# Optimization experiments

Measured on AMD Instinct MI355X. Metric: run time of the kernel, lower is better.

Reference implementation:

```python
"""One inference step (2 trunk layers) of a hybrid causal decoder, run for a prompt group and a sample group sharing one set of weights.

Layer l: x += 0.5*SwiGLU_a(RMSNorm(x)); x += Mixer_l(RMSNorm(x)); x += 0.5*SwiGLU_b(RMSNorm(x)).
  even l: one combined input projection -> [sliding-window GQA with sinks + T5 relative bias | multi-scale causal pooling]
          -> concat -> one output projection.
  odd l : chunked gMLP spatial gating unit (128-position causal chunks, 4 head groups).
Final RMSNorm.

Inputs:
  x_prompt    (BATCH, SEQ, D_MODEL)            positions 0..SEQ-1
  x_sample    (DEC_BATCH, DEC_SEQ, D_MODEL)    positions PAST_LEN..PAST_LEN+DEC_SEQ-1
  state_win_k (N_EVEN, DEC_BATCH, WINDOW, N_KV_A, HEAD_DIM)  last WINDOW keys (positions PAST_LEN-WINDOW..PAST_LEN-1)
  state_win_v (N_EVEN, DEC_BATCH, WINDOW, N_KV_A, HEAD_DIM)  last WINDOW values
  state_pool  (N_EVEN, DEC_BATCH, POOL_BUF, POOL_WIDTH)      last POOL_BUF pooling-mixer input rows
  weights (see setup_inputs)
Outputs (tuple):
  y_prompt          (BATCH, SEQ, D_MODEL)
  y_sample          (DEC_BATCH, DEC_SEQ, D_MODEL)
  new_win_k_prompt  (N_EVEN, BATCH, WINDOW, N_KV_A, HEAD_DIM)
  new_win_v_prompt  (N_EVEN, BATCH, WINDOW, N_KV_A, HEAD_DIM)
  new_pool_prompt   (N_EVEN, BATCH, POOL_BUF, POOL_WIDTH)
  new_win_k_sample  (N_EVEN, DEC_BATCH, WINDOW, N_KV_A, HEAD_DIM)
  new_win_v_sample  (N_EVEN, DEC_BATCH, WINDOW, N_KV_A, HEAD_DIM)
  new_pool_sample   (N_EVEN, DEC_BATCH, POOL_BUF, POOL_WIDTH)
  new_sgu_v_sample  (N_ODD, DEC_BATCH, DEC_SEQ, SGU_WIDTH)   v rows opening the new 128-chunk
"""
import math
import jax, jax.numpy as jnp
from jax import lax


D_MODEL = 1024
BATCH = 8
SEQ = 2048
DEPTH = 2
DEC_BATCH = 128
DEC_SEQ = 4
PAST_LEN = 16384

N_HEADS_A = 8
N_KV_A = 2
HEAD_DIM = 64
GQA_GROUP = N_HEADS_A // N_KV_A
WINDOW = 128
ATTN_WIDTH = N_HEADS_A * HEAD_DIM
KV_WIDTH = N_KV_A * HEAD_DIM
N_BUCKETS = 32
MAX_DISTANCE = 128
POOL_WINDOWS = (2, 4, 8, 16)
N_POOL_GROUPS = len(POOL_WINDOWS)
POOL_GROUP = 128
POOL_WIDTH = N_POOL_GROUPS * POOL_GROUP
POOL_BUF = max(POOL_WINDOWS) - 1
IN_EVEN = ATTN_WIDTH + 2 * KV_WIDTH + POOL_WIDTH
CHUNK = 128
SGU_WIDTH = 1024
SGU_GROUPS = 4
SGU_GROUP_W = SGU_WIDTH // SGU_GROUPS
D_FF = 2816
N_EVEN = (DEPTH + 1) // 2
N_ODD = DEPTH // 2
EPS = 1e-6
NEG = -1e30


def rmsnorm(x, g):
    xf = x.astype(jnp.float32)
    y = xf * lax.rsqrt(jnp.mean(xf * xf, axis=-1, keepdims=True) + EPS)
    return (y * g.astype(jnp.float32)).astype(x.dtype)


def macaron_half(x, g, wg, wu, wd):
    h = rmsnorm(x, g)
    return x + 0.5 * ((jax.nn.silu(h @ wg) * (h @ wu)) @ wd)


def t5_bucket(dist):
    n = jnp.maximum(dist, 0)
    max_exact = N_BUCKETS // 2
    nf = jnp.maximum(n, 1).astype(jnp.float32)
    large = max_exact + (jnp.log(nf / max_exact) / math.log(MAX_DISTANCE / max_exact)
                         * (N_BUCKETS - max_exact)).astype(jnp.int32)
    large = jnp.minimum(large, N_BUCKETS - 1)
    return jnp.where(n < max_exact, n, large)


def band_attention(q, k, v, dist, valid, sink, rel_bias):
    B, N, Q = q.shape[:3]
    S = k.shape[2]
    qg = q.reshape(B, N, Q, N_KV_A, GQA_GROUP, HEAD_DIM)
    logits = jnp.einsum('bnqkgd,bnskd->bnkgqs', qg, k).astype(jnp.float32) * (HEAD_DIM ** -0.5)
    bias = rel_bias[t5_bucket(dist)].astype(jnp.float32)
    bias = bias.transpose(2, 0, 1).reshape(N_KV_A, GQA_GROUP, Q, S)
    logits = jnp.where(valid[None, :, None, None], logits + bias, NEG)
    s = sink.astype(jnp.float32).reshape(N_KV_A, GQA_GROUP, 1, 1)
    m = jnp.maximum(jnp.max(logits, axis=-1, keepdims=True), s)
    p = jnp.exp(logits - m)
    p = p / (jnp.sum(p, axis=-1, keepdims=True) + jnp.exp(s - m))
    out = jnp.einsum('bnkgqs,bnskd->bnqkgd', p.astype(v.dtype), v)
    return out.reshape(B, N, Q, ATTN_WIDTH)


def attn_prompt(q, k, v, sink, rel_bias):
    B, S = q.shape[:2]
    nb = S // WINDOW
    qb = q.reshape(B, nb, WINDOW, N_HEADS_A, HEAD_DIM)

    def band(t):
        tp = jnp.concatenate([jnp.zeros_like(t[:, :WINDOW]), t], axis=1)
        tp = tp.reshape(B, nb + 1, WINDOW, N_KV_A, HEAD_DIM)
        return jnp.concatenate([tp[:, :-1], tp[:, 1:]], axis=2)

    kb, vb = band(k), band(v)
    qi = jnp.arange(WINDOW)[:, None] + WINDOW
    kj = jnp.arange(2 * WINDOW)[None, :]
    dist = qi - kj
    blk = jnp.arange(nb)[:, None, None]
    valid = (dist >= 0) & (dist < WINDOW) & (blk * WINDOW + kj - WINDOW >= 0)
    out = band_attention(qb, kb, vb, dist, valid, sink, rel_bias)
    return out.reshape(B, S, ATTN_WIDTH)


def attn_sample(q, k, v, buf_k, buf_v, sink, rel_bias):
    B, T = q.shape[:2]
    kk = jnp.concatenate([buf_k.astype(k.dtype), k], axis=1)
    vv = jnp.concatenate([buf_v.astype(v.dtype), v], axis=1)
    dist = (WINDOW + jnp.arange(T))[:, None] - jnp.arange(WINDOW + T)[None, :]
    valid = ((dist >= 0) & (dist < WINDOW))[None]
    out = band_attention(q[:, None], kk[:, None], vv[:, None], dist, valid, sink, rel_bias)
    return out.reshape(B, T, ATTN_WIDTH), kk[:, -WINDOW:], vv[:, -WINDOW:]


def pool_mix(u, ctx, pos0, w_pool, scale):
    B, T = u.shape[:2]
    z = jnp.concatenate([ctx.astype(u.dtype), u], axis=1)
    zf = z.astype(jnp.float32)
    cs = jnp.concatenate([jnp.zeros_like(zf[:, :1]), jnp.cumsum(zf, axis=1)], axis=1)
    end = cs[:, POOL_BUF + 1:]
    pos = pos0 + jnp.arange(T)
    means = []
    for g, w in enumerate(POOL_WINDOWS):
        sl = slice(g * POOL_GROUP, (g + 1) * POOL_GROUP)
        start = cs[:, POOL_BUF + 1 - w: POOL_BUF + 1 - w + T, sl]
        cnt = jnp.minimum(pos + 1, w).astype(jnp.float32)[None, :, None]
        means.append((end[..., sl] - start) / cnt)
    d = jnp.concatenate(means, axis=-1) - zf[:, POOL_BUF:]
    d = d.astype(u.dtype).reshape(B, T, N_POOL_GROUPS, POOL_GROUP)
    y = jnp.einsum('btgc,gcd->btgd', d, w_pool).reshape(B, T, POOL_WIDTH)
    return y * scale, z[:, -POOL_BUF:]


def even_mixer(h, prompt, buf_k, buf_v, buf_pool, w_in, w_out, sink, rel_bias, w_pool, pool_scale):
    B, T = h.shape[:2]
    proj = h @ w_in
    q, k, v, up = jnp.split(proj, [ATTN_WIDTH, ATTN_WIDTH + KV_WIDTH, ATTN_WIDTH + 2 * KV_WIDTH], axis=-1)
    q = q.reshape(B, T, N_HEADS_A, HEAD_DIM)
    k = k.reshape(B, T, N_KV_A, HEAD_DIM)
    v = v.reshape(B, T, N_KV_A, HEAD_DIM)
    if prompt:
        a = attn_prompt(q, k, v, sink, rel_bias)
        nk, nv = k[:, -WINDOW:], v[:, -WINDOW:]
        p, npool = pool_mix(up, jnp.zeros((B, POOL_BUF, POOL_WIDTH), up.dtype), 0, w_pool, pool_scale)
    else:
        a, nk, nv = attn_sample(q, k, v, buf_k, buf_v, sink, rel_bias)
        p, npool = pool_mix(up, buf_pool, PAST_LEN, w_pool, pool_scale)
    y = jnp.concatenate([a, p], axis=-1) @ w_out
    return y, nk, nv, npool


def odd_mixer(h, w_in, g_v, w_s, b_s, w_out):
    B, T = h.shape[:2]
    uv = jax.nn.gelu(h @ w_in)
    u, v = jnp.split(uv, 2, axis=-1)
    v = rmsnorm(v, g_v)
    L = min(T, CHUNK)
    nc = T // L
    vc = v.reshape(B, nc, L, SGU_GROUPS, SGU_GROUP_W)
    w = jnp.tril(w_s[:, :L, :L])
    mixed = jnp.einsum('gts,bnsgc->bntgc', w, vc) + b_s[:, :L].T[:, :, None]
    y = (u * mixed.reshape(B, T, SGU_WIDTH)) @ w_out
    return y, v


def setup_inputs(seed: int = 0) -> dict:
    key = jax.random.key(seed)
    ks = jax.random.split(key, 21)

    def nrm(k, shape, s):
        return jax.random.normal(k, shape, jnp.float32) * s

    return {
        'x_prompt': nrm(ks[0], (BATCH, SEQ, D_MODEL), 1.0),
        'x_sample': nrm(ks[1], (DEC_BATCH, DEC_SEQ, D_MODEL), 1.0),
        'state_win_k': nrm(ks[2], (N_EVEN, DEC_BATCH, WINDOW, N_KV_A, HEAD_DIM), 1.0),
        'state_win_v': nrm(ks[3], (N_EVEN, DEC_BATCH, WINDOW, N_KV_A, HEAD_DIM), 1.0),
        'state_pool': nrm(ks[4], (N_EVEN, DEC_BATCH, POOL_BUF, POOL_WIDTH), 1.0),
        'rel_bias': nrm(ks[5], (N_BUCKETS, N_HEADS_A), 0.5),
        'norm_gains': 1.0 + nrm(ks[6], (DEPTH, 3, D_MODEL), 0.05),
        'final_gain': 1.0 + nrm(ks[7], (D_MODEL,), 0.05),
        'ffn_gate': nrm(ks[8], (DEPTH, 2, D_MODEL, D_FF), D_MODEL ** -0.5),
        'ffn_up': nrm(ks[9], (DEPTH, 2, D_MODEL, D_FF), D_MODEL ** -0.5),
        'ffn_down': nrm(ks[10], (DEPTH, 2, D_FF, D_MODEL), D_FF ** -0.5),
        'w_in_even': nrm(ks[11], (N_EVEN, D_MODEL, IN_EVEN), D_MODEL ** -0.5),
        'w_out_even': nrm(ks[12], (N_EVEN, ATTN_WIDTH + POOL_WIDTH, D_MODEL), (ATTN_WIDTH + POOL_WIDTH) ** -0.5),
        'attn_sinks': nrm(ks[13], (N_EVEN, N_HEADS_A), 1.0),
        'w_pool': nrm(ks[14], (N_EVEN, N_POOL_GROUPS, POOL_GROUP, POOL_GROUP), POOL_GROUP ** -0.5),
        'pool_scale': 1.0 + nrm(ks[15], (N_EVEN, POOL_WIDTH), 0.1),
        'w_in_odd': nrm(ks[16], (N_ODD, D_MODEL, 2 * SGU_WIDTH), D_MODEL ** -0.5),
        'sgu_norm': 1.0 + nrm(ks[17], (N_ODD, SGU_WIDTH), 0.05),
        'w_spatial': nrm(ks[18], (N_ODD, SGU_GROUPS, CHUNK, CHUNK), CHUNK ** -0.5),
        'b_spatial': 1.0 + nrm(ks[19], (N_ODD, SGU_GROUPS, CHUNK), 0.1),
        'w_out_odd': nrm(ks[20], (N_ODD, SGU_WIDTH, D_MODEL), SGU_WIDTH ** -0.5),
    }


def reference(x_prompt, x_sample, state_win_k, state_win_v, state_pool, rel_bias, norm_gains, final_gain,
              ffn_gate, ffn_up, ffn_down, w_in_even, w_out_even, attn_sinks, w_pool, pool_scale,
              w_in_odd, sgu_norm, w_spatial, b_spatial, w_out_odd):
    xp, xs = x_prompt, x_sample
    kp_l, vp_l, pp_l, ks_l, vs_l, ps_l, sv_l = [], [], [], [], [], [], []
    for l in range(DEPTH):
        fa = (norm_gains[l, 0], ffn_gate[l, 0], ffn_up[l, 0], ffn_down[l, 0])
        fb = (norm_gains[l, 2], ffn_gate[l, 1], ffn_up[l, 1], ffn_down[l, 1])
        xp, xs = macaron_half(xp, *fa), macaron_half(xs, *fa)
        hp, hs = rmsnorm(xp, norm_gains[l, 1]), rmsnorm(xs, norm_gains[l, 1])
        if l % 2 == 0:
            e = l // 2
            wts = (w_in_even[e], w_out_even[e], attn_sinks[e], rel_bias, w_pool[e], pool_scale[e])
            yp, kp, vp, pp = even_mixer(hp, True, None, None, None, *wts)
            ys, k_s, v_s, p_s = even_mixer(hs, False, state_win_k[e], state_win_v[e], state_pool[e], *wts)
            kp_l.append(kp); vp_l.append(vp); pp_l.append(pp)
            ks_l.append(k_s); vs_l.append(v_s); ps_l.append(p_s)
        else:
            o = l // 2
            wts = (w_in_odd[o], sgu_norm[o], w_spatial[o], b_spatial[o], w_out_odd[o])
            yp, _ = odd_mixer(hp, *wts)
            ys, sv = odd_mixer(hs, *wts)
            sv_l.append(sv)
        xp, xs = xp + yp, xs + ys
        xp, xs = macaron_half(xp, *fb), macaron_half(xs, *fb)
    y_prompt = rmsnorm(xp, final_gain)
    y_sample = rmsnorm(xs, final_gain)
    new_win_k_prompt = jnp.stack(kp_l)
    new_win_v_prompt = jnp.stack(vp_l)
    new_pool_prompt = jnp.stack(pp_l)
    new_win_k_sample = jnp.stack(ks_l)
    new_win_v_sample = jnp.stack(vs_l)
    new_pool_sample = jnp.stack(ps_l)
    new_sgu_v_sample = jnp.stack(sv_l)
    return (y_prompt, y_sample, new_win_k_prompt, new_win_v_prompt, new_pool_prompt,
            new_win_k_sample, new_win_v_sample, new_pool_sample, new_sgu_v_sample)
```

## Files before the change

### kernel.hip

```cpp
#include <hip/hip_runtime.h>
#include <cstdio>
#include <cstdint>

#define LAS __attribute__((address_space(3)))
#define GAS __attribute__((address_space(1)))
#define DI __device__ __forceinline__
typedef unsigned short bf16_t;
typedef short bf16x8 __attribute__((ext_vector_type(8)));
typedef float f32x4 __attribute__((ext_vector_type(4)));
typedef float f32x2 __attribute__((ext_vector_type(2)));
typedef float f32x16 __attribute__((ext_vector_type(16)));
typedef unsigned u32x4 __attribute__((ext_vector_type(4)));
typedef unsigned u32x2 __attribute__((ext_vector_type(2)));
typedef __bf16 bf16x2_t __attribute__((ext_vector_type(2)));

#ifndef PHM
#define PHM 0xffff
#endif
#ifndef MK_PER_PHASE
#define MK_PER_PHASE 0
#endif

constexpr int DM = 1024, NBATCH = 8, SEQ = 2048, DBATCH = 128, DSEQ = 4;
constexpr int MP = NBATCH * SEQ, MS = DBATCH * DSEQ, MROWS = MP + MS;
constexpr int FF = 2816, NGU = 2 * FF, NIN0 = 1280, NIN1 = 2048;
constexpr float EPS = 1e-6f, NEGV = -1e30f, LOG2E = 1.4426950408889634f;

constexpr size_t WS_CTL = 0, CTL_BYTES = 1u << 20;
constexpr size_t SZ_WGU = (size_t)NGU * DM * 2, SZ_WD = (size_t)DM * FF * 2;
constexpr size_t WS_WGU = CTL_BYTES;
constexpr size_t WS_WD = WS_WGU + 4 * SZ_WGU;
constexpr size_t WS_WIN0 = WS_WD + 4 * SZ_WD;
constexpr size_t WS_WOUT0 = WS_WIN0 + (size_t)NIN0 * DM * 2;
constexpr size_t WS_WIN1 = WS_WOUT0 + (size_t)DM * DM * 2;
constexpr size_t WS_WOUT1 = WS_WIN1 + (size_t)NIN1 * DM * 2;
constexpr size_t WS_WPT = WS_WOUT1 + (size_t)DM * DM * 2;
constexpr size_t WS_WST = WS_WPT + 4 * 128 * 128 * 2;
constexpr size_t WS_BIAS = WS_WST + 4 * 128 * 128 * 2;
constexpr size_t SZ_SSP = (size_t)16 * MROWS * 4;
constexpr size_t WS_SSP = WS_BIAS + 8 * 128 * 4;
constexpr size_t WS_XB = WS_SSP + 8 * SZ_SSP;
constexpr size_t WS_ACT = WS_XB + (size_t)MROWS * DM * 2;
constexpr size_t WS_END = WS_ACT + (size_t)MROWS * FF * 2;
constexpr size_t WS_Q = WS_ACT, WS_K = WS_Q + (size_t)MROWS * 512 * 2, WS_V = WS_K + (size_t)MROWS * 128 * 2, WS_UP = WS_V + (size_t)MROWS * 128 * 2, WS_CAT = WS_UP + (size_t)MROWS * 512 * 2;
constexpr size_t WS_U = WS_ACT, WS_V1 = WS_U + (size_t)MROWS * 1024 * 2;
static_assert(WS_CAT + (size_t)MROWS * 1024 * 2 <= WS_END && WS_V1 + (size_t)MROWS * 1024 * 2 <= WS_END && WS_END <= 268435456, "d_ws map");

constexpr size_t O_Y = 0, O_KP = (size_t)MROWS * DM, O_VP = O_KP + 8 * 128 * 128, O_PP = O_VP + 8 * 128 * 128, O_KS = O_PP + 8 * 15 * 512,
                 O_VS = O_KS + (size_t)128 * 128 * 128, O_PS = O_VS + (size_t)128 * 128 * 128, O_SV = O_PS + (size_t)128 * 15 * 512, O_END = O_SV + (size_t)128 * 4 * 1024;

constexpr int CW_BAR = 4096, CW_FIN = 7680;
constexpr int GRID = 256;
constexpr int RING_BYTES = 131072, MISC_OFF = RING_BYTES, RS_OFF = RING_BYTES + 1024, LDS_BYTES = 147456;

DI unsigned pk2(float lo, float hi) { f32x2 v = {lo, hi}; bf16x2_t b = __builtin_convertvector(v, bf16x2_t); return __builtin_bit_cast(unsigned, b); }
DI float bflo(unsigned w) { return __uint_as_float(w << 16); }
DI float bfhi(unsigned w) { return __uint_as_float(w & 0xffff0000u); }
DI float bf2f(bf16_t b) { return __uint_as_float((unsigned)b << 16); }
DI bf16_t f2bf(float f) { return (bf16_t)(pk2(f, 0.f) & 0xffffu); }
DI void st4_wt(float* p, float v) { asm volatile("global_store_dword %0, %1, off sc1\n\ts_nop 1" :: "v"(p), "v"(v) : "memory"); }
DI void wait_count(unsigned* c, unsigned need) {
    for (unsigned sp = 0; __hip_atomic_load(c, __ATOMIC_RELAXED, __HIP_MEMORY_SCOPE_AGENT) < need && sp < (1u << 18); ++sp) __builtin_amdgcn_s_sleep(2);
    __builtin_amdgcn_fence(__ATOMIC_ACQUIRE, "agent");
    asm volatile("s_waitcnt vmcnt(0)" ::: "memory");
}
DI float fexp(float x) { return __builtin_amdgcn_exp2f(x * LOG2E); }
DI float wave_sum(float v) {
#pragma unroll
    for (int o = 1; o < 64; o <<= 1) v += __shfl_xor(v, o);
    return v;
}

namespace pg8 {
constexpr int BM = 256, BK = 64, HALF = 128, HTB = HALF * BK * 2, STAGE_BYTES = 8 * HTB, NXCD = 8, WGM = 8;
__host__ __device__ __forceinline__ int lds_byte(int r, int c) { const int st = (r >> 4) * 2 + (c >> 5), rr = r & 15, cc = c & 31, ob = rr * 64 + cc * 2; return st * 1024 + (ob ^ (((ob >> 9) & 1) << 5)); }
__host__ __device__ __forceinline__ void stage_rc(int b, int& R, int& C) { const int st = b / 1024, sb = b % 1024, swz = sb ^ (((sb >> 9) & 1) << 5); R = (st >> 1) * 16 + swz / 64; C = (st & 1) * 32 + (swz % 64) / 2; }
__host__ __device__ __forceinline__ int perm32(int rho) { const int n = rho >> 4, i = rho & 15; return 8 * (i >> 2) + 4 * n + (i & 3); }

struct Unit { int pm, pn; };
struct Gemm { const bf16_t* A; const bf16_t* Bt; int M, N, K; };

struct Order {
    int nM, nN, nwg, G, c;
    const float* ssp; LAS float* rs;
    DI void init(int M, int N, int G_, int c_) { nM = M / BM; nN = N / BM; nwg = nM * nN; G = G_; c = c_; }
    DI bool next(int i, Unit& u) const {
        const long L = (long)i * G + c; if (L >= nwg) return false;
        int wgid = (int)L; { const int q = nwg / NXCD, r = nwg % NXCD, xcd = wgid % NXCD, off = wgid / NXCD; wgid = (xcd < r ? xcd * (q + 1) : r * (q + 1) + (xcd - r) * q) + off; }
        const int nig = WGM * nN, gid = wgid / nig, fm = gid * WGM, gsz = (nM - fm) < WGM ? (nM - fm) : WGM;
        u.pm = fm + ((wgid % nig) % gsz); u.pn = (wgid % nig) / gsz; return true;
    }
    DI void rs_all(int tid) const {
        if (ssp) { const int row = tid >> 1, half = tid & 1; float s[6];
            float pv[6][8];
#pragma unroll
            for (int i = 0; i < 6; ++i) { Unit u; if (!next(i, u)) next(0, u); const float* p = ssp + (size_t)(8 * half) * MROWS + u.pm * BM + row;
#pragma unroll
                for (int k = 0; k < 8; ++k) pv[i][k] = p[(size_t)k * MROWS]; }
#pragma unroll
            for (int i = 0; i < 6; ++i) s[i] = ((pv[i][0] + pv[i][1]) + (pv[i][2] + pv[i][3])) + ((pv[i][4] + pv[i][5]) + (pv[i][6] + pv[i][7]));
#pragma unroll
            for (int i = 0; i < 6; ++i) { float t = s[i]; t += __shfl_xor(t, 1); if (!half) rs[i * 256 + row] = rsqrtf(t * (1.0f / DM) + EPS); } }
    }
    DI void a_ready(const Unit& u, int slot, int tid) const {
        if (ssp) {
            const int row = tid >> 1, half = tid & 1;
            const float* p = ssp + (size_t)(8 * half) * MROWS + u.pm * BM + row;
            float s = 0.f;
#pragma unroll
            for (int k = 0; k < 8; ++k) s += p[(size_t)k * MROWS];
            s += __shfl_xor(s, 1);
            if (!half) rs[slot * 256 + row] = rsqrtf(s * (1.0f / DM) + EPS);
        }
    }
};

constexpr int STRIP_OFF = RS_OFF + 6 * 1024;
static_assert(STRIP_OFF + 8192 <= LDS_BYTES && STRIP_OFF % 16 == 0, "strip ring LDS map");
template <class Epi, class Sched, bool ALIGN_EPI, bool SP2, bool STRIP = false>
DI void gemm_phase(LAS unsigned char* lds, const Gemm g, const Sched& S, const Epi& E, const int tid) {
    const int wid = __builtin_amdgcn_readfirstlane(tid >> 6), lane = tid & 63, wr = wid >> 2, wc = wid & 3, fr = lane & 15, fq = lane >> 4;
    const int K = g.K, nt = K / BK;
    unsigned voffA[2], voffB[2];
#pragma unroll
    for (int i = 0; i < 2; ++i) { int R, C; stage_rc(tid * 16 + i * 8192, R, C); const int Rb = (R & ~31) + perm32(R & 31);
        voffA[i] = (unsigned)(R * K + C) * 2u; voffB[i] = (unsigned)(Rb * K + C) * 2u; }
    const size_t kstep = (size_t)(BK * 2);
    const size_t hstep = (size_t)HALF * K * 2;
    const size_t tstep = 2 * hstep;
    const unsigned ldsw = (unsigned)wid * 1024u;
    const int aoff = lds_byte(wr * 64 + fr, fq * 8), boff = lds_byte(wc * 32 + fr, fq * 8) + 4 * HTB;
#define PG8_SA(b, h) (((b) * 2 + (h)) * HTB)
#define PG8_SB(b, h) ((4 + (b) * 2 + (h)) * HTB)
#define PG8_STAGE(bufoff, gbase, voff) do { _Pragma("unroll") for (int _i = 0; _i < 2; ++_i) { \
        asm volatile("s_mov_b32 m0, %1\n\ts_nop 0\n\tglobal_load_lds_dwordx4 %0, %2" \
                     :: "v"((voff)[_i]), "s"((unsigned)(size_t)(lds + (bufoff) + ldsw + _i * 8192)), "s"((const char*)(gbase)) : "memory"); } } while (0)
#define PG8_LDA(dst, b, h) do { _Pragma("unroll") for (int m = 0; m < 4; ++m) _Pragma("unroll") for (int k = 0; k < 2; ++k) dst[m][k] = *(const LAS bf16x8*)(lds + PG8_SA(b, h) + aoff + m * 2048 + k * 1024); } while (0)
#define PG8_LDB(dst, b, h) do { _Pragma("unroll") for (int n = 0; n < 2; ++n) _Pragma("unroll") for (int k = 0; k < 2; ++k) dst[n][k] = *(const LAS bf16x8*)(lds + (PG8_SB(b, h) - 4 * HTB) + boff + n * 2048 + k * 1024); } while (0)
#define PG8_MMA(ai, bj, At, Bt) do { __builtin_amdgcn_s_setprio(1); _Pragma("unroll") for (int m = 0; m < 4; ++m) _Pragma("unroll") for (int n = 0; n < 2; ++n) _Pragma("unroll") for (int k = 0; k < 2; ++k) \
        acc[ai][bj][m][n] = __builtin_amdgcn_mfma_f32_16x16x32_bf16(Bt[n][k], At[m][k], acc[ai][bj][m][n], 0, 0, 0); __builtin_amdgcn_s_setprio(0); } while (0)
#define PG8_WAIT_V(n) asm volatile("s_waitcnt vmcnt(" #n ")" ::: "memory")
#define PG8_WAIT_L(n) asm volatile("s_waitcnt lgkmcnt(" #n ")" ::: "memory")
#define PG8_WAIT_L0 do { __builtin_amdgcn_s_waitcnt(0xC07F); asm volatile("" ::: "memory"); } while (0)
#define PG8_BAR __builtin_amdgcn_s_barrier()
#define PG8_SCHED __builtin_amdgcn_sched_barrier(0)
    Unit cur, nxt; int ui = 0;
    if (!S.next(0, cur)) return;
    f32x4 acc[2][2][4][2];
#pragma unroll
    for (int a = 0; a < 2; ++a)
#pragma unroll
        for (int b = 0; b < 2; ++b)
#pragma unroll
            for (int m = 0; m < 4; ++m)
#pragma unroll
                for (int n = 0; n < 2; ++n) acc[a][b][m][n] = (f32x4){0.f, 0.f, 0.f, 0.f};
    bf16x8 At[4][2], B0[2][2], B1[2][2];
    const char* cA = (const char*)g.A + (size_t)cur.pm * tstep; const char* cB = (const char*)g.Bt + (size_t)cur.pn * tstep;
    f32x4 accS[2] = {{0.f, 0.f, 0.f, 0.f}, {0.f, 0.f, 0.f, 0.f}}; bf16x8 As; int sp = 0; const char* sA = nullptr;
    const int shi = (wid >> 1) & 1;
#define PG8_SSTG(stg, gsrc) asm volatile("s_mov_b32 m0, %1\n\ts_nop 0\n\tglobal_load_lds_dwordx4 %0, %2" :: "v"(voffA[0]), "s"((unsigned)(size_t)(lds + STRIP_OFF + ((stg) + shi) * 2048 + (wid & 1) * 1024)), \
        "s"((gsrc) + (size_t)shi * kstep - (size_t)((wid >> 1) * 16) * K * 2) : "memory")
#define PG8_LDS(stg, k) As = *(const LAS bf16x8*)(lds + STRIP_OFF + (stg) * 2048 + (aoff - wr * 8192) + (k) * 1024)
#define PG8_SMMA(k) do { __builtin_amdgcn_s_setprio(1); if (cur.pm & 1) { _Pragma("unroll") for (int n = 0; n < 2; ++n) accS[n] = __builtin_amdgcn_mfma_f32_16x16x32_bf16(B1[n][k], As, accS[n], 0, 0, 0); } \
        else { _Pragma("unroll") for (int n = 0; n < 2; ++n) accS[n] = __builtin_amdgcn_mfma_f32_16x16x32_bf16(B0[n][k], As, accS[n], 0, 0, 0); } __builtin_amdgcn_s_setprio(0); } while (0)
    if constexpr (STRIP) {
        sA = (const char*)g.A + ((size_t)MP + (size_t)(cur.pm >> 1) * 16) * K * 2;
        PG8_SSTG(0, sA); }
    if constexpr (SP2) {
        PG8_STAGE(PG8_SB(0, 0), cB, voffB); PG8_STAGE(PG8_SB(0, 1), cB + hstep, voffB); PG8_STAGE(PG8_SA(0, 0), cA, voffA); PG8_STAGE(PG8_SA(0, 1), cA + hstep, voffA);
        S.rs_all(tid);
        if (wr == 1) PG8_BAR;
        PG8_WAIT_V(2); PG8_BAR;
        PG8_STAGE(PG8_SB(1, 0), cB + kstep, voffB); PG8_STAGE(PG8_SA(1, 0), cA + kstep, voffA); PG8_STAGE(PG8_SB(1, 1), cB + hstep + kstep, voffB);
        PG8_WAIT_V(6); PG8_BAR;
    } else {
        S.a_ready(cur, 0, tid);
        PG8_STAGE(PG8_SB(0, 0), cB, voffB); PG8_STAGE(PG8_SA(0, 0), cA, voffA); PG8_STAGE(PG8_SB(0, 1), cB + hstep, voffB); PG8_STAGE(PG8_SA(0, 1), cA + hstep, voffA);
        if (wr == 1) PG8_BAR;
        PG8_WAIT_V(4); PG8_BAR;
        PG8_STAGE(PG8_SB(1, 0), cB + kstep, voffB); PG8_STAGE(PG8_SA(1, 0), cA + kstep, voffA); PG8_STAGE(PG8_SB(1, 1), cB + hstep + kstep, voffB);
        PG8_WAIT_V(6); PG8_BAR;
    }
    for (;;) {
        const bool has_next = S.next(ui + 1, nxt);
        const char* nA = has_next ? (const char*)g.A + (size_t)nxt.pm * tstep : cA; const char* nB = has_next ? (const char*)g.Bt + (size_t)nxt.pn * tstep : cB;
        const char* nsA = (STRIP && has_next) ? (const char*)g.A + ((size_t)MP + (size_t)(nxt.pm >> 1) * 16) * K * 2 : sA;
        for (int t = 0; t < nt; t += 2) {
            const bool last = (t == nt - 2);
            const char* a1 = cA + (size_t)(t + 1) * kstep;
            const char* a2 = last ? nA : cA + (size_t)(t + 2) * kstep; const char* b2 = last ? nB : cB + (size_t)(t + 2) * kstep;
            const char* a3 = a2 + kstep; const char* b3 = b2 + kstep;
            if constexpr (SP2 && STRIP) {
            const char* s2 = last ? nsA : sA + (size_t)(t + 2) * kstep;
            PG8_LDB(B0, 0, 0); PG8_LDB(B1, 0, 1); PG8_SCHED; PG8_LDA(At, 0, 0); if (wr == 0) PG8_LDS(2 * sp, 0); PG8_STAGE(PG8_SA(1, 1), a1 + hstep, voffA);
            PG8_WAIT_V(8); PG8_WAIT_L0; PG8_BAR; PG8_MMA(0, 0, At, B0); PG8_MMA(0, 1, At, B1); if (wr == 0) PG8_SMMA(0); PG8_BAR; PG8_SCHED;
            PG8_LDA(At, 0, 1); if (wr == 0) PG8_LDS(2 * sp, 1); PG8_SSTG(2 * (sp ^ 1), s2); PG8_STAGE(PG8_SB(0, 0), b2, voffB); PG8_STAGE(PG8_SB(0, 1), b2 + hstep, voffB); PG8_STAGE(PG8_SA(0, 0), a2, voffA);
            PG8_WAIT_V(9); PG8_WAIT_L0; PG8_BAR; PG8_MMA(1, 0, At, B0); PG8_MMA(1, 1, At, B1); if (wr == 0) PG8_SMMA(1); PG8_BAR; PG8_SCHED;
            PG8_LDB(B0, 1, 0); PG8_LDB(B1, 1, 1); PG8_SCHED; PG8_LDA(At, 1, 0); if (wr == 0) PG8_LDS(2 * sp + 1, 0); PG8_STAGE(PG8_SA(0, 1), a2 + hstep, voffA);
            PG8_WAIT_V(9); PG8_WAIT_L0; PG8_BAR; PG8_MMA(0, 0, At, B0); PG8_MMA(0, 1, At, B1); if (wr == 0) PG8_SMMA(0); PG8_BAR; PG8_SCHED;
            PG8_LDA(At, 1, 1); if (wr == 0) PG8_LDS(2 * sp + 1, 1); PG8_STAGE(PG8_SB(1, 0), b3, voffB); PG8_STAGE(PG8_SB(1, 1), b3 + hstep, voffB); PG8_STAGE(PG8_SA(1, 0), a3, voffA);
            PG8_WAIT_V(8); PG8_WAIT_L0; PG8_BAR; PG8_MMA(1, 0, At, B0); PG8_MMA(1, 1, At, B1); if (wr == 0) PG8_SMMA(1); PG8_BAR; PG8_SCHED;
            sp ^= 1;
            } else if constexpr (SP2) {
            PG8_LDB(B0, 0, 0); PG8_LDB(B1, 0, 1); PG8_SCHED; PG8_LDA(At, 0, 0); PG8_STAGE(PG8_SA(1, 1), a1 + hstep, voffA);
            PG8_WAIT_V(8); PG8_WAIT_L0; PG8_BAR; PG8_MMA(0, 0, At, B0); PG8_MMA(0, 1, At, B1); PG8_BAR; PG8_SCHED;
            PG8_LDA(At, 0, 1); PG8_STAGE(PG8_SB(0, 0), b2, voffB); PG8_STAGE(PG8_SB(0, 1), b2 + hstep, voffB); PG8_STAGE(PG8_SA(0, 0), a2, voffA);
            PG8_WAIT_V(8); PG8_WAIT_L0; PG8_BAR; PG8_MMA(1, 0, At, B0); PG8_MMA(1, 1, At, B1); PG8_BAR; PG8_SCHED;
            PG8_LDB(B0, 1, 0); PG8_LDB(B1, 1, 1); PG8_SCHED; PG8_LDA(At, 1, 0); PG8_STAGE(PG8_SA(0, 1), a2 + hstep, voffA);
            PG8_WAIT_V(8); PG8_WAIT_L0; PG8_BAR; PG8_MMA(0, 0, At, B0); PG8_MMA(0, 1, At, B1); PG8_BAR; PG8_SCHED;
            PG8_LDA(At, 1, 1); PG8_STAGE(PG8_SB(1, 0), b3, voffB); PG8_STAGE(PG8_SB(1, 1), b3 + hstep, voffB); PG8_STAGE(PG8_SA(1, 0), a3, voffA);
            PG8_WAIT_V(8); PG8_WAIT_L0; PG8_BAR; PG8_MMA(1, 0, At, B0); PG8_MMA(1, 1, At, B1); PG8_BAR; PG8_SCHED;
            } else {
            PG8_LDB(B0, 0, 0); PG8_SCHED; PG8_LDA(At, 0, 0); PG8_STAGE(PG8_SA(1, 1), a1 + hstep, voffA);
            PG8_WAIT_L(8); PG8_BAR; PG8_WAIT_L(0); PG8_MMA(0, 0, At, B0); PG8_BAR; PG8_SCHED;
            PG8_LDB(B1, 0, 1); PG8_STAGE(PG8_SB(0, 0), b2, voffB);
            PG8_BAR; PG8_WAIT_L(0); PG8_MMA(0, 1, At, B1); PG8_BAR;
            PG8_LDA(At, 0, 1); PG8_STAGE(PG8_SA(0, 0), a2, voffA);
            PG8_BAR; PG8_WAIT_L(0); PG8_MMA(1, 0, At, B0); PG8_BAR; PG8_SCHED;
            PG8_STAGE(PG8_SB(0, 1), b2 + hstep, voffB);
            PG8_WAIT_V(6); PG8_BAR; PG8_MMA(1, 1, At, B1); PG8_BAR;
            PG8_LDB(B0, 1, 0); PG8_SCHED; PG8_LDA(At, 1, 0); PG8_STAGE(PG8_SA(0, 1), a2 + hstep, voffA);
            PG8_WAIT_L(8); PG8_BAR; PG8_WAIT_L(0); PG8_MMA(0, 0, At, B0); PG8_BAR; PG8_SCHED;
            PG8_LDB(B1, 1, 1); PG8_STAGE(PG8_SB(1, 0), b3, voffB);
            PG8_BAR; PG8_WAIT_L(0); PG8_MMA(0, 1, At, B1); PG8_BAR;
            PG8_LDA(At, 1, 1); PG8_STAGE(PG8_SA(1, 0), a3, voffA);
            PG8_BAR; PG8_WAIT_L(0); PG8_MMA(1, 0, At, B0); PG8_BAR; PG8_SCHED;
            PG8_STAGE(PG8_SB(1, 1), b3 + hstep, voffB);
            PG8_WAIT_V(6); PG8_BAR; PG8_MMA(1, 1, At, B1); PG8_BAR;
            }
        }
        if constexpr (ALIGN_EPI) { if (wr == 0) PG8_BAR; }
        if constexpr (STRIP) { E.strip(accS, cur, (LAS float*)(lds + RS_OFF), wr, wc, fr, fq); accS[0] = accS[1] = (f32x4){0.f, 0.f, 0.f, 0.f}; sA = nsA; }
        E(acc, cur, (const LAS float*)(S.rs + ui * 256), wr, wc, fr, fq);
        if (!has_next) break;
#pragma unroll
        for (int a = 0; a < 2; ++a)
#pragma unroll
            for (int b = 0; b < 2; ++b)
#pragma unroll
                for (int m = 0; m < 4; ++m)
#pragma unroll
                    for (int n = 0; n < 2; ++n) acc[a][b][m][n] = (f32x4){0.f, 0.f, 0.f, 0.f};
        cur = nxt; cA = nA; cB = nB; ++ui;
        if constexpr (ALIGN_EPI) { if (wr == 1) PG8_BAR; }
    }
    PG8_WAIT_V(0);
    if constexpr (!ALIGN_EPI) { if (wr == 0) PG8_BAR; }
    PG8_BAR;
#undef PG8_SA
#undef PG8_SB
#undef PG8_STAGE
#undef PG8_SSTG
#undef PG8_LDS
#undef PG8_SMMA
#undef PG8_LDA
#undef PG8_LDB
#undef PG8_MMA
#undef PG8_WAIT_V
#undef PG8_WAIT_L
#undef PG8_WAIT_L0
#undef PG8_BAR
#undef PG8_SCHED
}
}
using pg8::Unit;

struct EpiSwiGLU {
    bf16_t* O;
    DI void operator()(f32x4 (&acc)[2][2][4][2], const Unit& u, const LAS float* rs, int wr, int wc, int fr, int fq) const {
        const int col0 = u.pn * 128 + wc * 32 + 8 * fq;
#pragma unroll
        for (int ai = 0; ai < 2; ++ai)
#pragma unroll
            for (int m = 0; m < 4; ++m) {
                const int rl = ai * 128 + wr * 64 + m * 16 + fr; const float r = rs[rl], rn = -r * LOG2E, rr = r * r;
                f32x2 o[4];
#pragma unroll
                for (int n = 0; n < 2; ++n)
#pragma unroll
                    for (int h = 0; h < 2; ++h) {
                        const f32x2 g = {acc[ai][0][m][n][2 * h], acc[ai][0][m][n][2 * h + 1]}, uu = {acc[ai][1][m][n][2 * h], acc[ai][1][m][n][2 * h + 1]};
                        const f32x2 w = g * rn;
                        const f32x2 d = (f32x2){__builtin_amdgcn_exp2f(w.x), __builtin_amdgcn_exp2f(w.y)} + 1.0f;
                        const f32x2 sg = (f32x2){__builtin_amdgcn_rcpf(d.x), __builtin_amdgcn_rcpf(d.y)} * rr;
                        o[n * 2 + h] = (g * uu) * sg; }
                u32x4 w; w.x = pk2(o[0].x, o[0].y); w.y = pk2(o[1].x, o[1].y); w.z = pk2(o[2].x, o[2].y); w.w = pk2(o[3].x, o[3].y);
                *(u32x4*)(O + (size_t)(u.pm * 256 + rl) * FF + col0) = w;
            }
    }
};
struct EpiResid {
    const float* in_lo; const float* in_hi;
    bf16_t* XB; float* ssp; float s;
    DI void operator()(f32x4 (&acc)[2][2][4][2], const Unit& u, const LAS float* rs, int wr, int wc, int fr, int fq) const { run(acc, u, wr, wc, fr, fq); }
    DI void run(const f32x4 (&acc)[2][2][4][2], const Unit& u, int wr, int wc, int fr, int fq) const {
        u32x4 xr[2][4][2];
#pragma unroll
        for (int ai = 0; ai < 2; ++ai)
#pragma unroll
            for (int m = 0; m < 4; ++m)
#pragma unroll
                for (int bj = 0; bj < 2; ++bj)
                    xr[ai][m][bj] = *(const u32x4*)(XB + (size_t)(u.pm * 256 + ai * 128 + wr * 64 + m * 16 + fr) * DM + u.pn * 256 + bj * 128 + wc * 32 + 8 * fq);
        asm volatile("" ::: "memory");
#pragma unroll
        for (int ai = 0; ai < 2; ++ai) {
#pragma unroll
            for (int m = 0; m < 4; ++m) {
                const int row = u.pm * 256 + ai * 128 + wr * 64 + m * 16 + fr; f32x2 q2 = {0.f, 0.f};
#pragma unroll
                for (int bj = 0; bj < 2; ++bj) {
                    const size_t off = (size_t)row * DM + u.pn * 256 + bj * 128 + wc * 32 + 8 * fq; const u32x4 x = xr[ai][m][bj];
                    const f32x4 a = (f32x4){bflo(x.x), bfhi(x.x), bflo(x.y), bfhi(x.y)} + acc[ai][bj][m][0] * s, b = (f32x4){bflo(x.z), bfhi(x.z), bflo(x.w), bfhi(x.w)} + acc[ai][bj][m][1] * s;
                    u32x4 w; w.x = pk2(a[0], a[1]); w.y = pk2(a[2], a[3]); w.z = pk2(b[0], b[1]); w.w = pk2(b[2], b[3]);
                    *(u32x4*)(XB + off) = w;
                    const f32x2 a0 = {a[0], a[1]}, a1 = {a[2], a[3]}, b0 = {b[0], b[1]}, b1 = {b[2], b[3]};
                    q2 = q2 + a0 * a0; q2 = q2 + a1 * a1; q2 = q2 + b0 * b0; q2 = q2 + b1 * b1;
                }
                float q = q2.x + q2.y; q += __shfl_xor(q, 16); q += __shfl_xor(q, 32);
                if (fq == 0) ssp[(size_t)(u.pn * 4 + wc) * MROWS + row] = q;
            }
        }
        asm volatile("" ::: "memory");
    }
    DI void strip(const f32x4 (&accS)[2], const Unit& u, LAS float* ls, int wr, int wc, int fr, int fq) const {
        asm volatile("" : "+v"(fr), "+v"(fq));
        const int row = MP + (u.pm >> 1) * 16 + fr, bj = u.pm & 1;
        if (wr == 0) {
            const size_t off = (size_t)row * DM + u.pn * 256 + bj * 128 + wc * 32 + 8 * fq;
            const u32x4 x = *(const u32x4*)(XB + off);
            const f32x4 a = (f32x4){bflo(x.x), bfhi(x.x), bflo(x.y), bfhi(x.y)} + accS[0] * s, b = (f32x4){bflo(x.z), bfhi(x.z), bflo(x.w), bfhi(x.w)} + accS[1] * s;
            u32x4 w; w.x = pk2(a[0], a[1]); w.y = pk2(a[2], a[3]); w.z = pk2(b[0], b[1]); w.w = pk2(b[2], b[3]);
            *(u32x4*)(XB + off) = w;
            float q = (a[0] * a[0] + a[1] * a[1]) + (a[2] * a[2] + a[3] * a[3]) + (b[0] * b[0] + b[1] * b[1]) + (b[2] * b[2] + b[3] * b[3]);
            q += __shfl_xor(q, 16); q += __shfl_xor(q, 32);
            if (fq == 0) ls[fr * 4 + wc] = q;
        }
        asm volatile("s_waitcnt lgkmcnt(0)" ::: "memory"); __builtin_amdgcn_s_barrier(); asm volatile("" ::: "memory");
        if (wr == 0 && wc == 0 && fq < 2) {
            const float p = ls[fr * 4 + 2 * fq] + ls[fr * 4 + 2 * fq + 1];
            ssp[(size_t)(u.pn * 4 + bj * 2 + fq) * MROWS + row] = p; }
    }
};
struct EpiFinal {
    bf16_t* XB; float s; float* Y; const float* gain; float* xs; unsigned* cnt;
    DI void operator()(f32x4 (&acc)[2][2][4][2], const Unit& u, const LAS float* rs, int wr, int wc, int fr, int fq) const { run_final(acc, u, (LAS float*)rs, wr, wc, fr, fq); }
    DI void run_final(f32x4 (&acc)[2][2][4][2], const Unit& u, LAS float* ls, int wr, int wc, int fr, int fq) const {
        const int tid = (wr * 4 + wc) * 64 + fq * 16 + fr;
#pragma unroll
        for (int ai = 0; ai < 2; ++ai) {
#pragma unroll
            for (int m = 0; m < 4; ++m) { float q = 0.f; u32x4 xin[2];
#pragma unroll
                for (int bj = 0; bj < 2; ++bj) xin[bj] = *(const u32x4*)(XB + (size_t)(u.pm * 256 + ai * 128 + wr * 64 + m * 16 + fr) * DM + u.pn * 256 + bj * 128 + wc * 32 + 8 * fq);
#pragma unroll
                for (int bj = 0; bj < 2; ++bj) { const u32x4 x = xin[bj];
                    const f32x4 a = (f32x4){bflo(x.x), bfhi(x.x), bflo(x.y), bfhi(x.y)} + acc[ai][bj][m][0] * s, b = (f32x4){bflo(x.z), bfhi(x.z), bflo(x.w), bfhi(x.w)} + acc[ai][bj][m][1] * s;
                    acc[ai][bj][m][0] = a; acc[ai][bj][m][1] = b;
                    q += (a[0] * a[0] + a[1] * a[1]) + (a[2] * a[2] + a[3] * a[3]) + (b[0] * b[0] + b[1] * b[1]) + (b[2] * b[2] + b[3] * b[3]); }
                q += __shfl_xor(q, 16); q += __shfl_xor(q, 32);
                if (fq == 0) ls[(ai * 128 + wr * 64 + m * 16 + fr) * 4 + wc] = q; }
        }
        asm volatile("s_waitcnt lgkmcnt(0)" ::: "memory"); __builtin_amdgcn_s_barrier(); asm volatile("" ::: "memory");
        if (tid < 256) { const float p = (ls[tid * 4] + ls[tid * 4 + 1]) + (ls[tid * 4 + 2] + ls[tid * 4 + 3]); st4_wt(xs + (size_t)(u.pm * 256 + tid) * 4 + u.pn, p); }
        asm volatile("s_waitcnt vmcnt(0) lgkmcnt(0)" ::: "memory"); __builtin_amdgcn_s_barrier(); asm volatile("" ::: "memory");
        if (tid == 0) { __hip_atomic_fetch_add(cnt + 64 * u.pm, 1u, __ATOMIC_RELAXED, __HIP_MEMORY_SCOPE_AGENT); wait_count(cnt + 64 * u.pm, 4u); }
        asm volatile("" ::: "memory"); __builtin_amdgcn_s_barrier(); asm volatile("" ::: "memory");
        if (tid < 256) { const f32x4 p4 = *(const f32x4*)(xs + (size_t)(u.pm * 256 + tid) * 4); ls[1024 + tid] = rsqrtf(((p4[0] + p4[1]) + (p4[2] + p4[3])) * (1.0f / DM) + EPS); }
        asm volatile("s_waitcnt vmcnt(0) lgkmcnt(0)" ::: "memory"); __builtin_amdgcn_s_barrier(); asm volatile("" ::: "memory");
#pragma unroll
        for (int ai = 0; ai < 2; ++ai)
#pragma unroll
            for (int m = 0; m < 4; ++m) { const int rl = ai * 128 + wr * 64 + m * 16 + fr; const float r = ls[1024 + rl];
#pragma unroll
                for (int bj = 0; bj < 2; ++bj) { const int col = u.pn * 256 + bj * 128 + wc * 32 + 8 * fq; const size_t off = (size_t)(u.pm * 256 + rl) * DM + col;
                    *(f32x4*)(Y + off) = acc[ai][bj][m][0] * r * *(const f32x4*)(gain + col); *(f32x4*)(Y + off + 4) = acc[ai][bj][m][1] * r * *(const f32x4*)(gain + col + 4); } }
    }
};
struct EpiProj0 {
    bf16_t *Q, *K, *V, *UP;
    DI void operator()(f32x4 (&acc)[2][2][4][2], const Unit& u, const LAS float* rs, int wr, int wc, int fr, int fq) const {
#pragma unroll
        for (int bj = 0; bj < 2; ++bj) {
            bf16_t* base; int pitch, c0; float sc = 1.f;
            if (u.pn < 2) { base = Q; pitch = 512; c0 = u.pn * 256 + bj * 128; sc = 0.125f; }
            else if (u.pn == 2) { base = bj ? V : K; pitch = 128; c0 = 0; }
            else { base = UP; pitch = 512; c0 = (u.pn - 3) * 256 + bj * 128; }
            c0 += wc * 32 + 8 * fq;
#pragma unroll
            for (int ai = 0; ai < 2; ++ai)
#pragma unroll
                for (int m = 0; m < 4; ++m) {
                    const int rl = ai * 128 + wr * 64 + m * 16 + fr; const float r = rs[rl] * sc;
                    const f32x4 a = acc[ai][bj][m][0] * r, b = acc[ai][bj][m][1] * r;
                    u32x4 w; w.x = pk2(a[0], a[1]); w.y = pk2(a[2], a[3]); w.z = pk2(b[0], b[1]); w.w = pk2(b[2], b[3]);
                    *(u32x4*)(base + (size_t)(u.pm * 256 + rl) * pitch + c0) = w;
                }
        }
    }
};
constexpr float GELU_A = -1.5957691216057308f * LOG2E, GELU_B = GELU_A * 0.044715f;
DI float gelu_tanh(float x) { const float u2 = 1.5957691216057308f * (x + 0.044715f * x * x * x); return x * __builtin_amdgcn_rcpf(1.0f + __builtin_amdgcn_exp2f(-u2 * LOG2E)); }
struct EpiGeluUV {
    bf16_t *U, *V1; float* ssp;
    DI void operator()(f32x4 (&acc)[2][2][4][2], const Unit& u, const LAS float* rs, int wr, int wc, int fr, int fq) const {
        const bool isv = u.pn >= 4; bf16_t* base = isv ? V1 : U; const int pc = (isv ? u.pn - 4 : u.pn) * 256;
#pragma unroll
        for (int ai = 0; ai < 2; ++ai)
#pragma unroll
            for (int m = 0; m < 4; ++m) {
                const int rl = ai * 128 + wr * 64 + m * 16 + fr, row = u.pm * 256 + rl; const float r = rs[rl]; f32x2 q2 = {0.f, 0.f};
#pragma unroll
                for (int bj = 0; bj < 2; ++bj) {
                    f32x2 o[4], xx[4], ww[4], dd[4];
#pragma unroll
                    for (int p = 0; p < 4; ++p) { xx[p] = (f32x2){acc[ai][bj][m][p >> 1][2 * (p & 1)], acc[ai][bj][m][p >> 1][2 * (p & 1) + 1]} * r; ww[p] = xx[p] * ((xx[p] * xx[p]) * GELU_B + GELU_A); }
#pragma unroll
                    for (int p = 0; p < 4; ++p) dd[p] = (f32x2){__builtin_amdgcn_exp2f(ww[p].x), __builtin_amdgcn_exp2f(ww[p].y)};
#pragma unroll
                    for (int p = 0; p < 4; ++p) dd[p] = dd[p] + 1.0f;
#pragma unroll
                    for (int p = 0; p < 4; ++p) dd[p] = (f32x2){__builtin_amdgcn_rcpf(dd[p].x), __builtin_amdgcn_rcpf(dd[p].y)};
#pragma unroll
                    for (int p = 0; p < 4; ++p) { o[p] = xx[p] * dd[p]; q2 = q2 + o[p] * o[p]; }
                    u32x4 w; w.x = pk2(o[0].x, o[0].y); w.y = pk2(o[1].x, o[1].y); w.z = pk2(o[2].x, o[2].y); w.w = pk2(o[3].x, o[3].y);
                    *(u32x4*)(base + (size_t)row * DM + pc + bj * 128 + wc * 32 + 8 * fq) = w;
                }
                if (isv) { float q = q2.x + q2.y; q += __shfl_xor(q, 16); q += __shfl_xor(q, 32); if (fq == 0) ssp[(size_t)((u.pn - 4) * 4 + wc) * MROWS + row] = q; }
            }
    }
};

#define XB_TMO      128
#define XB_XCNT(j)  (256  + 64 * (j))
#define XB_XSUB(j)  (1280 + 64 * (j))
#define XB_XGEN(j)  (2304 + 64 * (j))
#define XB_TOP      3328
#define XB_TOPGEN   3392
#define XCD_BAR_WORDS 3456
#define XB_SPIN_CAP (1u << 18)
DI unsigned xb_ld(unsigned* p)              { return __hip_atomic_load(p, __ATOMIC_RELAXED, __HIP_MEMORY_SCOPE_AGENT); }
DI unsigned xb_add(unsigned* p, unsigned v) { return __hip_atomic_fetch_add(p, v, __ATOMIC_RELAXED, __HIP_MEMORY_SCOPE_AGENT); }
DI unsigned xb_xcc_id() { return (unsigned)__builtin_amdgcn_s_getreg((3 << 11) | 20) & 0xFu; }
#define XB_SPIN(cond, bar) do { unsigned _sp = 0; while (cond) { __builtin_amdgcn_s_sleep(1); \
    if ((++_sp & 255u) == 0u) { if (xb_ld(&(bar)[XB_TMO])) break; if (_sp > XB_SPIN_CAP) { atomicAdd(&(bar)[XB_TMO], 1u); break; } } } } while (0)
struct XcdBarrier { unsigned* bar; unsigned x; volatile LAS unsigned* st; };
DI XcdBarrier xcd_barrier_post(unsigned* bar, volatile LAS unsigned* st) {
    XcdBarrier b; b.bar = bar; b.x = xb_xcc_id(); b.st = st;
    if (threadIdx.x == 0) (void)xb_add(&bar[XB_XCNT(b.x)], 1u);
    return b;
}
DI void xcd_barrier_complete(unsigned* bar, unsigned x, unsigned& nloc, unsigned& nx) {
    const unsigned G = GRID;
    unsigned sum, cnt, mine, sp = 0u;
    for (;;) {
        sum = 0u; cnt = 0u; mine = 0u;
#pragma unroll
        for (unsigned j = 0; j < 16; ++j) { const unsigned c = xb_ld(&bar[XB_XCNT(j)]); sum += c; cnt += (c > 0u) ? 1u : 0u; mine = (j == x) ? c : mine; }
        if (sum == G) break;
        __builtin_amdgcn_s_sleep(1);
        if ((++sp & 255u) == 0u) { if (xb_ld(&bar[XB_TMO])) break; if (sp > XB_SPIN_CAP) { atomicAdd(&bar[XB_TMO], 1u); break; } }
    }
    nloc = mine > 0u ? mine : 1u; nx = cnt > 0u ? cnt : 1u;
}
DI void xcd_barrier(const XcdBarrier& b) {
    asm volatile("s_waitcnt vmcnt(0)" ::: "memory");
    __syncthreads();
    if (threadIdx.x == 0) {
        unsigned* bar = b.bar;
        __builtin_amdgcn_s_waitcnt(0);
        unsigned nloc = b.st[0], nx = b.st[1];
        if (nloc == 0u) { xcd_barrier_complete(bar, b.x, nloc, nx); b.st[0] = nloc; b.st[1] = nx; }
        const unsigned old = xb_add(&bar[XB_XSUB(b.x)], 1u);
        const unsigned gen = old / nloc;
        if (old + 1u == (gen + 1u) * nloc) {
            asm volatile("buffer_inv sc1" ::: "memory");
            __builtin_amdgcn_fence(__ATOMIC_RELEASE, "agent");
            asm volatile("s_waitcnt vmcnt(0)" ::: "memory");
            const unsigned og = xb_add(&bar[XB_TOP], 1u);
            const unsigned tg = og / nx;
            if (og + 1u == (tg + 1u) * nx) xb_add(&bar[XB_TOPGEN], 1u);
            else XB_SPIN(xb_ld(&bar[XB_TOPGEN]) == tg, bar);
            xb_add(&bar[XB_XGEN(b.x)], 1u);
            asm volatile("s_waitcnt vmcnt(0)" ::: "memory");
        } else {
            asm volatile("buffer_inv sc1" ::: "memory");
            XB_SPIN(xb_ld(&bar[XB_XGEN(b.x)]) == gen, bar);
            asm volatile("s_waitcnt vmcnt(0)" ::: "memory");
        }
    }
    __syncthreads();
}

struct TrD { const float* W; const float* gain; bf16_t* WT; int K, N, mode, item; };
DI void tr_load(const TrD& d, int lane, f32x4 (&v)[8], float (&g)[8]) {
    const int nblk = d.N / 32, kb = d.item / nblk, nb = d.item % nblk, k0 = 64 * kb, n0 = 32 * nb, kr = lane >> 3, n4 = (lane & 7) * 4;
#pragma unroll
    for (int i = 0; i < 8; ++i) v[i] = *(const f32x4*)(d.W + (size_t)(k0 + 8 * i + kr) * d.N + n0 + n4);
#pragma unroll
    for (int i = 0; i < 8; ++i) g[i] = d.gain ? d.gain[k0 + 8 * i + kr] : 1.0f;
}
DI void tr_finish(const TrD& d, LAS float* scr, int lane, const f32x4 (&v)[8], const float (&g)[8]) {
    const int nblk = d.N / 32, kb = d.item / nblk, nb = d.item % nblk, k0 = 64 * kb, n0 = 32 * nb, kr = lane >> 3, n4 = (lane & 7) * 4;
#pragma unroll
    for (int i = 0; i < 8; ++i) { LAS float* p = scr + (8 * i + kr) * 33 + n4; p[0] = v[i][0] * g[i]; p[1] = v[i][1] * g[i]; p[2] = v[i][2] * g[i]; p[3] = v[i][3] * g[i]; }
    asm volatile("s_waitcnt lgkmcnt(0)" ::: "memory");
    const int c = lane & 7;
#pragma unroll
    for (int j = 0; j < 4; ++j) { const int n = (lane >> 3) + 8 * j; const LAS float* s = scr + (8 * c) * 33 + n;
        u32x4 o; o.x = pk2(s[0 * 33], s[1 * 33]); o.y = pk2(s[2 * 33], s[3 * 33]); o.z = pk2(s[4 * 33], s[5 * 33]); o.w = pk2(s[6 * 33], s[7 * 33]);
        const int ng = n0 + n; const int row = d.mode == 0 ? ng : ((ng >> 7) * 256 + (ng & 127) + (d.mode == 2 ? 128 : 0));
        *(u32x4*)(d.WT + (size_t)row * d.K + k0 + 8 * c) = o; }
    asm volatile("s_waitcnt lgkmcnt(0)" ::: "memory");
}

struct Args { const float* in[21]; float* out; unsigned char* ws; int ph_lo, ph_hi; };
#define CAS __attribute__((address_space(4)))
struct KA { const CAS char* kp;
    DI const float* in(int i) const { return *(const float* const CAS*)(kp + 8 * i); }
    DI float* out() const { return *(float* const CAS*)(kp + 168); }
    DI unsigned char* ws() const { return *(unsigned char* const CAS*)(kp + 176); } };
static_assert(sizeof(Args) == 192, "Args layout");

DI void convert_set(const KA& a, LAS unsigned char* lds, int set, int ww, int nww, int wave, int lane) {
    asm volatile("" : "+v"(lane));
    unsigned char* ws = a.ws();
    LAS float* scr = (LAS float*)(lds + wave * 16384);
    const float* gains = a.in(6);
    constexpr int I_GU = (DM / 64) * (FF / 32), I_D = (FF / 64) * (DM / 32), I_IN0 = (DM / 64) * (NIN0 / 32), I_SQ = (DM / 64) * (DM / 32), I_IN1 = (DM / 64) * (NIN1 / 32), I_P = 2 * 4;
    auto mat_items = [&](int id) -> int { return id < 8 ? I_GU : id < 12 ? I_D : id == 12 ? I_IN0 : id == 14 ? I_IN1 : id < 16 ? I_SQ : I_P; };
    auto mat_desc = [&](int id, int item) -> TrD {
        if (id < 8) { const int lh = id & 3, up = id >> 2, l = lh >> 1, h = lh & 1;
            return TrD{a.in(up ? 9 : 8) + (size_t)lh * DM * FF, gains + (l * 3 + (h ? 2 : 0)) * DM, (bf16_t*)(ws + WS_WGU + lh * SZ_WGU), DM, FF, 1 + up, item}; }
        if (id < 12) { const int lh = id - 8; return TrD{a.in(10) + (size_t)lh * FF * DM, nullptr, (bf16_t*)(ws + WS_WD + lh * SZ_WD), FF, DM, 0, item}; }
        if (id == 12) return TrD{a.in(11), gains + 1 * DM, (bf16_t*)(ws + WS_WIN0), DM, NIN0, 0, item};
        if (id == 13) return TrD{a.in(12), nullptr, (bf16_t*)(ws + WS_WOUT0), DM, DM, 0, item};
        if (id == 14) return TrD{a.in(16), gains + 4 * DM, (bf16_t*)(ws + WS_WIN1), DM, NIN1, 0, item};
        if (id == 15) return TrD{a.in(20), nullptr, (bf16_t*)(ws + WS_WOUT1), DM, DM, 0, item};
        const int g = id - 16; return TrD{a.in(14) + (size_t)g * 128 * 128, nullptr, (bf16_t*)(ws + WS_WPT) + (size_t)g * 128 * 128, 128, 128, 0, item};
    };
    const unsigned long long lists[4] = { 0ull | (4ull << 5) | (16ull << 10) | (17ull << 15) | (18ull << 20) | (19ull << 25),
                                          8ull | (12ull << 5) | (13ull << 10),
                                          1ull | (5ull << 5) | (9ull << 10) | (2ull << 15) | (6ull << 20) | (10ull << 25) | (14ull << 30) | (15ull << 35),
                                          3ull | (7ull << 5) | (11ull << 10) };
    const int counts[4] = {6, 3, 8, 3};
    const unsigned long long lst = set == 0 ? lists[0] : set == 1 ? lists[1] : set == 2 ? lists[2] : lists[3];
    const int cnt = set == 0 ? counts[0] : set == 1 ? counts[1] : set == 2 ? counts[2] : counts[3];
    int total = 0;
    for (int k = 0; k < cnt; ++k) total += mat_items((int)((lst >> (5 * k)) & 31ull));
    auto decode = [&](int it) -> TrD { int r = it; int id = 0;
        for (int k = 0; k < cnt; ++k) { id = (int)((lst >> (5 * k)) & 31ull); const int n = mat_items(id); if (r < n) break; r -= n; }
        return mat_desc(id, r); };
    {
        f32x4 va[8], vb[8]; float ga[8], gb[8]; TrD d0, d1;
        int it = ww;
        if (it < total) { d0 = decode(it); tr_load(d0, lane, va, ga); }
#pragma unroll 1
        for (; it < total; it += 2 * nww) {
            const bool has1 = it + nww < total;
            if (has1) { d1 = decode(it + nww); tr_load(d1, lane, vb, gb); }
            tr_finish(d0, scr, lane, va, ga);
            if (!has1) break;
            const bool has2 = it + 2 * nww < total;
            if (has2) { d0 = decode(it + 2 * nww); tr_load(d0, lane, va, ga); }
            tr_finish(d1, scr, lane, vb, gb);
            if (!has2) break;
        }
    }
}
DI void prologue(const KA& a, LAS unsigned char* lds, int gw, int NGW, int wave, int lane) {
    unsigned char* ws = a.ws();
    convert_set(a, lds, 0, gw, NGW, wave, lane);
    const int gt = gw * 64 + lane, NGT = NGW * 64;
    { const float* wsp = a.in(18); bf16_t* wst = (bf16_t*)(ws + WS_WST);
      for (int i = gt; i < 4 * 128 * 128; i += NGT) { const int s = i & 127, t = (i >> 7) & 127; wst[i] = f2bf(s <= t ? wsp[i] : 0.f); } }
    if (gt < 8 * 128) { const int h = gt >> 7, n = gt & 127; int bk = n;
        if (n >= 16) { const float nf = (float)n; int lg = 16 + (int)(logf(nf / 16.0f) / 2.0794415416798357f * 16.0f); bk = lg < 31 ? lg : 31; }
        ((float*)(ws + WS_BIAS))[gt] = a.in(5)[bk * 8 + h]; }
    bf16_t* XB = (bf16_t*)(ws + WS_XB); float* ssp0 = (float*)(ws + WS_SSP);
    {   const float* xp = a.in(0); const float* xs = a.in(1) - (size_t)MP * DM;
        auto ldrow = [&](int m, f32x4 (&v)[4]) { const f32x4* xr = (const f32x4*)((m < MP ? xp : xs) + (size_t)m * DM) + lane;
#pragma unroll
            for (int j = 0; j < 4; ++j) v[j] = xr[64 * j]; };
        auto fin = [&](int m, const f32x4 (&v)[4]) { float s = 0.f;
#pragma unroll
            for (int j = 0; j < 4; ++j) s += (v[j].x * v[j].x + v[j].y * v[j].y) + (v[j].z * v[j].z + v[j].w * v[j].w);
            s = wave_sum(s);
            u32x2* o8 = (u32x2*)(XB + (size_t)m * DM) + lane;
#pragma unroll
            for (int j = 0; j < 4; ++j) { u32x2 w; w.x = pk2(v[j].x, v[j].y); w.y = pk2(v[j].z, v[j].w); o8[64 * j] = w; }
            if (lane < 16) ssp0[(size_t)lane * MROWS + m] = lane == 0 ? s : 0.f; };
        f32x4 v0[4], v1[4], v2[4], v3[4];
#pragma unroll 1
        for (int m = gw; m < MROWS; m += 4 * NGW) {
            const bool h1 = m + NGW < MROWS, h2 = m + 2 * NGW < MROWS, h3 = m + 3 * NGW < MROWS;
            ldrow(m, v0); if (h1) ldrow(m + NGW, v1); if (h2) ldrow(m + 2 * NGW, v2); if (h3) ldrow(m + 3 * NGW, v3);
            fin(m, v0); if (h1) fin(m + NGW, v1); if (h2) fin(m + 2 * NGW, v2); if (h3) fin(m + 3 * NGW, v3);
        }
    }
}

DI void state_copies(const KA& a, int wt, int nwt) {
    asm volatile("" : "+v"(wt));
    float* out = a.out(); const float* sk = a.in(2); const float* sv = a.in(3); const float* sp = a.in(4);
#pragma unroll 4
    for (int i4 = wt; i4 < 128 * 3968; i4 += nwt) { const int b = i4 / 3968, rem = i4 - b * 3968; const size_t o = (size_t)b * 16384 + (size_t)rem * 4;
        *(f32x4*)(out + O_KS + o) = *(const f32x4*)(sk + o + 512); *(f32x4*)(out + O_VS + o) = *(const f32x4*)(sv + o + 512); }
#pragma unroll 4
    for (int i4 = wt; i4 < 128 * 1408; i4 += nwt) { const int b = i4 / 1408, rem = i4 - b * 1408; const size_t o = (size_t)b * 7680 + (size_t)rem * 4;
        *(f32x4*)(out + O_PS + o) = *(const f32x4*)(sp + o + 2048); }
}

DI int crow(int r, int hi) { return (r & 3) + 8 * (r >> 2) + 4 * hi; }
#define MFMA32(a, b, c) __builtin_amdgcn_mfma_f32_32x32x16_bf16((a), (b), (c), 0, 0, 0)
constexpr int KS_STRIDE = 144, VT_STRIDE = 520, KS_BYTES = 256 * KS_STRIDE;

DI float softmax5(f32x16 (&sc)[5], float sink) {
    float mx = NEGV;
#pragma unroll
    for (int t = 0; t < 5; ++t)
#pragma unroll
        for (int r = 0; r < 16; ++r) mx = fmaxf(mx, sc[t][r]);
    mx = fmaxf(mx, __shfl_xor(mx, 32));
    const float m = fmaxf(mx, sink);
    float l = 0.f;
#pragma unroll
    for (int t = 0; t < 5; ++t)
#pragma unroll
        for (int r = 0; r < 16; ++r) { const float p = fexp(sc[t][r] - m); sc[t][r] = p; l += p; }
    l += __shfl_xor(l, 32);
    l += fexp(sink - m);
    return 1.0f / l;
}
DI bf16x8 pack_step(const f32x16& x, int s) {
    u32x4 p; p.x = pk2(x[8 * s], x[8 * s + 1]); p.y = pk2(x[8 * s + 2], x[8 * s + 3]); p.z = pk2(x[8 * s + 4], x[8 * s + 5]); p.w = pk2(x[8 * s + 6], x[8 * s + 7]);
    return __builtin_bit_cast(bf16x8, p);
}

constexpr int BT_OFF = KS_BYTES + 64 * VT_STRIDE;
DI void fill_bias_table(LAS float* T, const float* bT, int lane) {
#pragma unroll
    for (int i = 0; i < 4; ++i) { const int k = lane + 64 * i, dist = 159 - k; if (k < 196) T[k] = (dist >= 0 && dist < 128) ? bT[dist & 127] : NEGV; }
}
DI void attn_prompt_item(int item, int tid, LAS unsigned char* lds, const bf16_t* Q, const bf16_t* Kb, const bf16_t* Vb, bf16_t* CAT, const float* biasT, const float* sinks) {
    asm volatile("" : "+v"(tid));
    const int lane = tid & 63, wid = __builtin_amdgcn_readfirstlane(tid >> 6), r32 = lane & 31, hi = lane >> 5;
    const int kvh = item & 1, j = (item >> 1) & 15, b = item >> 5;
    const int rowq0 = b * SEQ + j * 128, rowk0 = rowq0 - 128;
    LAS unsigned char* KS = lds; LAS unsigned char* VT = lds + KS_BYTES;
    const int g = wid >> 1, qh = wid & 1, hq = kvh * 4 + g;
    LAS float* T = (LAS float*)(lds + BT_OFF) + wid * 256;
    fill_bias_table(T, biasT + hq * 128, lane);
    {
        const int ch = tid & 7, key0 = tid >> 3; u32x4 kq[4], vq[4];
#pragma unroll
        for (int k = 0; k < 4; ++k) { const int key = key0 + 64 * k; const bool ok = (j > 0) || key >= 128; const size_t o = (size_t)(ok ? rowk0 + key : rowq0 + (key & 127)) * 128 + kvh * 64 + ch * 8;
            kq[k] = *(const u32x4*)(Kb + o); vq[k] = *(const u32x4*)(Vb + o); }
#pragma unroll
        for (int k = 0; k < 4; ++k) { const int key = key0 + 64 * k; const bool ok = (j > 0) || key >= 128;
            const u32x4 kv = ok ? kq[k] : (u32x4){0u, 0u, 0u, 0u}, vv = ok ? vq[k] : (u32x4){0u, 0u, 0u, 0u};
            *(LAS u32x4*)(KS + key * KS_STRIDE + ch * 16) = kv;
#pragma unroll
            for (int i = 0; i < 4; ++i) { const unsigned w = vv[i];
                *(LAS unsigned short*)(VT + (ch * 8 + 2 * i) * VT_STRIDE + key * 2) = (unsigned short)(w & 0xffffu);
                *(LAS unsigned short*)(VT + (ch * 8 + 2 * i + 1) * VT_STRIDE + key * 2) = (unsigned short)(w >> 16); } }
    }
    __syncthreads();
    const float sink = sinks[hq];
    const LAS float* Tl = T + (31 - r32 + 4 * hi);
#pragma unroll 1
    for (int qt = 0; qt < 2; ++qt) {
        const int qo = 64 * qh + 32 * qt;
        const LAS unsigned char* kbase = KS + (qo + r32) * KS_STRIDE + hi * 16;
        const LAS unsigned char* vbase = VT + r32 * VT_STRIDE + (qo + 4 * hi) * 2;
        bf16x8 qf[4];
#pragma unroll
        for (int s = 0; s < 4; ++s) qf[s] = *(const bf16x8*)(Q + (size_t)(rowq0 + qo + r32) * 512 + hq * 64 + 16 * s + 8 * hi);
        f32x16 sc[5];
#pragma unroll
        for (int t = 0; t < 5; ++t) {
            f32x16 acc; bf16x8 kf[4];
#pragma unroll
            for (int r = 0; r < 16; ++r) acc[r] = Tl[32 * t + (r & 3) + 8 * (r >> 2)];
#pragma unroll
            for (int s = 0; s < 4; ++s) kf[s] = *(const LAS bf16x8*)(kbase + t * 32 * KS_STRIDE + s * 32);
#pragma unroll
            for (int s = 0; s < 4; ++s) acc = MFMA32(kf[s], qf[s], acc);
            sc[t] = acc;
        }
        if (j == 0) {
            const int lim = qo + r32, d0 = 128 + r32 - 4 * hi;
#pragma unroll
            for (int t = 0; t < 5; ++t)
#pragma unroll
                for (int r = 0; r < 16; ++r) { const int dist = d0 - (32 * t + (r & 3) + 8 * (r >> 2)); if (dist > lim) sc[t][r] = NEGV; }
        }
        const float linv = softmax5(sc, sink);
        f32x16 o0 = {}, o1 = {};
#pragma unroll
        for (int t = 0; t < 5; ++t)
#pragma unroll
            for (int ks = 0; ks < 2; ++ks) {
                const bf16x8 pa = pack_step(sc[t], ks); const LAS unsigned char* vp = vbase + (32 * t + 16 * ks) * 2;
                { const u32x2 lo = *(const LAS u32x2*)(vp), h2 = *(const LAS u32x2*)(vp + 16);
                  const u32x4 vb = {lo.x, lo.y, h2.x, h2.y}; o0 = MFMA32(pa, __builtin_bit_cast(bf16x8, vb), o0); }
                { const u32x2 lo = *(const LAS u32x2*)(vp + 32 * VT_STRIDE), h2 = *(const LAS u32x2*)(vp + 32 * VT_STRIDE + 16);
                  const u32x4 vb = {lo.x, lo.y, h2.x, h2.y}; o1 = MFMA32(pa, __builtin_bit_cast(bf16x8, vb), o1); }
            }
#pragma unroll
        for (int r = 0; r < 16; ++r) { const int qq = crow(r, hi); const float li = __shfl(linv, qq);
            bf16_t* op = CAT + (size_t)(rowq0 + qo + qq) * DM + hq * 64 + r32;
            op[0] = f2bf(o0[r] * li); op[32] = f2bf(o1[r] * li); }
    }
    __syncthreads();
}

constexpr int SKS_OFF = 86016, SVT_STRIDE = 328, SVT_OFF = SKS_OFF + 160 * KS_STRIDE;
static_assert(SVT_OFF + 64 * SVT_STRIDE <= RING_BYTES && BT_OFF + 12 * 1024 <= SKS_OFF, "sample attention LDS map");
DI void attn_sample_item(int item, int tid, LAS unsigned char* lds, const bf16_t* Q, const bf16_t* Kb, const bf16_t* Vb, const float* sk, const float* sv, bf16_t* CAT, const float* biasT, const float* sinks) {
    asm volatile("" : "+v"(tid));
    const int lane = tid & 63, wid = __builtin_amdgcn_readfirstlane(tid >> 6), r32 = lane & 31, hi = lane >> 5, kvh = item & 1, b = item >> 1;
    LAS unsigned char* KS = lds + SKS_OFF; LAS unsigned char* VT = lds + SVT_OFF;
    LAS float* T4 = (LAS float*)(lds + BT_OFF) + 8 * 256;
    if (wid < 4) fill_bias_table(T4 + wid * 256, biasT + (kvh * 4 + wid) * 128, lane);
    {
        const int ch = tid & 7, key0 = tid >> 3; f32x4 kf[2][2], vf[2][2]; u32x4 kn = (u32x4){0u, 0u, 0u, 0u}, vn = kn;
#pragma unroll
        for (int k = 0; k < 2; ++k) { const size_t o = ((size_t)(b * 128 + key0 + 64 * k) * 2 + kvh) * 64 + ch * 8;
            kf[k][0] = *(const f32x4*)(sk + o); kf[k][1] = *(const f32x4*)(sk + o + 4); vf[k][0] = *(const f32x4*)(sv + o); vf[k][1] = *(const f32x4*)(sv + o + 4); }
        if (key0 < 4) { const size_t o = (size_t)(MP + b * 4 + key0) * 128 + kvh * 64 + ch * 8; kn = *(const u32x4*)(Kb + o); vn = *(const u32x4*)(Vb + o); }
#pragma unroll
        for (int k = 0; k < 3; ++k) { const int key = key0 + 64 * k; if (k == 2 && key0 >= 32) break;
            const u32x4 kv = k < 2 ? (u32x4){pk2(kf[k & 1][0][0], kf[k & 1][0][1]), pk2(kf[k & 1][0][2], kf[k & 1][0][3]), pk2(kf[k & 1][1][0], kf[k & 1][1][1]), pk2(kf[k & 1][1][2], kf[k & 1][1][3])} : kn;
            const u32x4 vv = k < 2 ? (u32x4){pk2(vf[k & 1][0][0], vf[k & 1][0][1]), pk2(vf[k & 1][0][2], vf[k & 1][0][3]), pk2(vf[k & 1][1][0], vf[k & 1][1][1]), pk2(vf[k & 1][1][2], vf[k & 1][1][3])} : vn;
            *(LAS u32x4*)(KS + key * KS_STRIDE + ch * 16) = kv;
#pragma unroll
            for (int i = 0; i < 4; ++i) { const unsigned w = vv[i];
                *(LAS unsigned short*)(VT + (ch * 8 + 2 * i) * SVT_STRIDE + key * 2) = (unsigned short)(w & 0xffffu);
                *(LAS unsigned short*)(VT + (ch * 8 + 2 * i + 1) * SVT_STRIDE + key * 2) = (unsigned short)(w >> 16); } }
    }
    __syncthreads();
    if (wid != 0) return;
    const int c = r32, g = (c >> 2) & 3, t = c & 3, hq = kvh * 4 + g; const bool cval = c < 16;
    const LAS float* Tl = T4 + g * 256 + (31 - t + 4 * hi);
    const LAS unsigned char* kbase = KS + r32 * KS_STRIDE + hi * 16;
    const LAS unsigned char* vbase = VT + r32 * SVT_STRIDE + (4 * hi) * 2;
    bf16x8 qf[4];
#pragma unroll
    for (int s = 0; s < 4; ++s) { qf[s] = (bf16x8){0, 0, 0, 0, 0, 0, 0, 0}; if (cval) qf[s] = *(const bf16x8*)(Q + (size_t)(MP + b * 4 + t) * 512 + hq * 64 + 16 * s + 8 * hi); }
    f32x16 sc[5];
#pragma unroll
    for (int kt = 0; kt < 5; ++kt) {
        f32x16 acc; bf16x8 kf[4];
#pragma unroll
        for (int r = 0; r < 16; ++r) acc[r] = Tl[32 * kt + (r & 3) + 8 * (r >> 2)];
#pragma unroll
        for (int s = 0; s < 4; ++s) kf[s] = *(const LAS bf16x8*)(kbase + kt * 32 * KS_STRIDE + s * 32);
#pragma unroll
        for (int s = 0; s < 4; ++s) acc = MFMA32(kf[s], qf[s], acc);
        sc[kt] = acc;
    }
    const float linv = softmax5(sc, sinks[hq]);
    f32x16 o0 = {}, o1 = {};
#pragma unroll
    for (int kt = 0; kt < 5; ++kt)
#pragma unroll
        for (int ks = 0; ks < 2; ++ks) {
            const bf16x8 pa = pack_step(sc[kt], ks); const LAS unsigned char* vp = vbase + (32 * kt + 16 * ks) * 2;
            { const u32x2 lo = *(const LAS u32x2*)(vp), h2 = *(const LAS u32x2*)(vp + 16);
              const u32x4 vb = {lo.x, lo.y, h2.x, h2.y}; o0 = MFMA32(pa, __builtin_bit_cast(bf16x8, vb), o0); }
            { const u32x2 lo = *(const LAS u32x2*)(vp + 32 * SVT_STRIDE), h2 = *(const LAS u32x2*)(vp + 32 * SVT_STRIDE + 16);
              const u32x4 vb = {lo.x, lo.y, h2.x, h2.y}; o1 = MFMA32(pa, __builtin_bit_cast(bf16x8, vb), o1); }
        }
#pragma unroll
    for (int r = 0; r < 8; ++r) { const int cc = crow(r, hi); const float li = __shfl(linv, cc); const int gg = cc >> 2, tt = cc & 3;
        bf16_t* op = CAT + (size_t)(MP + b * 4 + tt) * DM + (kvh * 4 + gg) * 64 + r32;
        op[0] = f2bf(o0[r] * li); op[32] = f2bf(o1[r] * li); }
}

constexpr int PD_STRIDE = 272, PD_BYTES = 32 * PD_STRIDE;
template <int W> DI void pool_fill(int row0, int g, LAS unsigned char* dl, const bf16_t* UP, const float* spool, int lane) {
    const int cl = 2 * lane, cg = g * 128 + cl;
    if (row0 < MP) {
        const int tpos0 = row0 & (SEQ - 1);
        constexpr int NR = 31 + W;
        float z0[NR], z1[NR];
#pragma unroll
        for (int q = 0; q < NR; ++q) { const int d = q - (W - 1); const bool ok = (tpos0 + d) >= 0; const int rr = ok ? row0 + d : row0;
            const unsigned u = *(const unsigned*)(UP + (size_t)rr * 512 + cg); z0[q] = ok ? bflo(u) : 0.f; z1[q] = ok ? bfhi(u) : 0.f; }
        float s0 = 0.f, s1 = 0.f;
#pragma unroll
        for (int q = 0; q < W - 1; ++q) { s0 += z0[q]; s1 += z1[q]; }
#pragma unroll
        for (int i = 0; i < 32; ++i) { s0 += z0[W - 1 + i]; s1 += z1[W - 1 + i]; const int c = tpos0 + i + 1; const float inv = (c < W) ? 1.0f / (float)c : 1.0f / (float)W;
            *(LAS unsigned*)(dl + i * PD_STRIDE + cl * 2) = pk2(s0 * inv - z0[W - 1 + i], s1 * inv - z1[W - 1 + i]); s0 -= z0[i]; s1 -= z1[i]; }
    } else {
        const int b0 = (row0 - MP) >> 2;
#pragma unroll 1
        for (int bb = 0; bb < 8; ++bb) { const int bq = b0 + bb;
            constexpr int NZ = W + 3; float z0[NZ], z1[NZ];
#pragma unroll
            for (int q = 0; q < NZ; ++q) { const int j = 16 - W + q;
                if (j < 15) { const f32x2 f = *(const f32x2*)(spool + ((size_t)bq * 15 + j) * 512 + cg); z0[q] = f.x; z1[q] = f.y; }
                else { const unsigned u = *(const unsigned*)(UP + (size_t)(MP + bq * 4 + j - 15) * 512 + cg); z0[q] = bflo(u); z1[q] = bfhi(u); } }
            float s0 = 0.f, s1 = 0.f;
#pragma unroll
            for (int q = 0; q < W - 1; ++q) { s0 += z0[q]; s1 += z1[q]; }
#pragma unroll
            for (int t = 0; t < 4; ++t) { s0 += z0[W - 1 + t]; s1 += z1[W - 1 + t];
                *(LAS unsigned*)(dl + (bb * 4 + t) * PD_STRIDE + cl * 2) = pk2(s0 * (1.0f / W) - z0[W - 1 + t], s1 * (1.0f / W) - z1[W - 1 + t]); s0 -= z0[t]; s1 -= z1[t]; }
        }
    }
}
DI void pool_item(int item, int nt_lo, int nt_hi, LAS unsigned char* dl, const bf16_t* UP, const float* spool, const bf16_t* WPT, const float* pscale, bf16_t* CAT, int lane) {
    asm volatile("" : "+v"(lane));
    const int g = item & 3, blk = item >> 2, row0 = blk * 32, r32 = lane & 31, hi = lane >> 5;
    if (g == 0) pool_fill<2>(row0, g, dl, UP, spool, lane); else if (g == 1) pool_fill<4>(row0, g, dl, UP, spool, lane);
    else if (g == 2) pool_fill<8>(row0, g, dl, UP, spool, lane); else pool_fill<16>(row0, g, dl, UP, spool, lane);
    asm volatile("s_waitcnt lgkmcnt(0)" ::: "memory");
    f32x16 acc[4] = {{}, {}, {}, {}};
    if (nt_hi - nt_lo == 4) {
        bf16x8 wb[8][4];
#pragma unroll
        for (int s = 0; s < 8; ++s)
#pragma unroll
            for (int nt = 0; nt < 4; ++nt) wb[s][nt] = *(const bf16x8*)(WPT + ((size_t)g * 128 + 32 * nt + r32) * 128 + 16 * s + 8 * hi);
#pragma unroll
        for (int s = 0; s < 8; ++s) { const bf16x8 af = *(const LAS bf16x8*)(dl + r32 * PD_STRIDE + (16 * s + 8 * hi) * 2);
#pragma unroll
            for (int nt = 0; nt < 4; ++nt) acc[nt] = MFMA32(af, wb[s][nt], acc[nt]); }
    } else {
        bf16x8 wb[8];
#pragma unroll
        for (int s = 0; s < 8; ++s) wb[s] = *(const bf16x8*)(WPT + ((size_t)g * 128 + 32 * nt_lo + r32) * 128 + 16 * s + 8 * hi);
        f32x16 a1 = {};
#pragma unroll
        for (int s = 0; s < 8; ++s) { const bf16x8 af = *(const LAS bf16x8*)(dl + r32 * PD_STRIDE + (16 * s + 8 * hi) * 2); a1 = MFMA32(af, wb[s], a1); }
#pragma unroll
        for (int nt = 0; nt < 4; ++nt) if (nt == nt_lo) acc[nt] = a1;
    }
#pragma unroll
    for (int nt = 0; nt < 4; ++nt) if (nt >= nt_lo && nt < nt_hi) { const float scl = pscale[g * 128 + 32 * nt + r32];
#pragma unroll
        for (int r = 0; r < 16; ++r) CAT[(size_t)(row0 + crow(r, hi)) * DM + 512 + g * 128 + 32 * nt + r32] = f2bf(acc[nt][r] * scl); }
    asm volatile("s_waitcnt lgkmcnt(0)" ::: "memory");
}

DI void mix0_phase(const KA& a, LAS unsigned char* lds, int tid, int bid, int gw, int NGW, int wave, int lane) {
    unsigned char* ws = a.ws();
    const bf16_t *Q = (const bf16_t*)(ws + WS_Q), *Kb = (const bf16_t*)(ws + WS_K), *Vb = (const bf16_t*)(ws + WS_V), *UP = (const bf16_t*)(ws + WS_UP);
    bf16_t* CAT = (bf16_t*)(ws + WS_CAT); const float* biasT = (const float*)(ws + WS_BIAS);
#ifndef MIXM
#define MIXM 15
#endif
    if (MIXM & 1) for (int it = bid; it < 256; it += GRID) attn_prompt_item(it, tid, lds, Q, Kb, Vb, CAT, biasT, a.in(13));
    if (MIXM & 2) for (int it = bid; it < 256; it += GRID) attn_sample_item(it, tid, lds, Q, Kb, Vb, a.in(2), a.in(3), CAT, biasT, a.in(13));
    if (MIXM & 4) { pool_item(gw, 0, 4, lds + wave * PD_BYTES, UP, a.in(4), (const bf16_t*)(ws + WS_WPT), a.in(15), CAT, lane);
        if (wave == 1) pool_item(2048 + (bid >> 2), bid & 3, (bid & 3) + 1, lds + wave * PD_BYTES, UP, a.in(4), (const bf16_t*)(ws + WS_WPT), a.in(15), CAT, lane); }
    if (!(MIXM & 8)) return;
    asm volatile("" : "+v"(lane));
    float* out = a.out(); const int gt = gw * 64 + lane; constexpr int NGT = GRID * 512;
    auto ld4 = [](const bf16_t* p) { const u32x2 w = *(const u32x2*)p; return (f32x4){bflo(w.x), bfhi(w.x), bflo(w.y), bfhi(w.y)}; };
    for (int i4 = gt; i4 < 128 * 4 * 32; i4 += NGT) { const int c = (i4 & 31) * 4, t = (i4 >> 5) & 3, b = i4 >> 7; const size_t r = (size_t)(MP + b * 4 + t) * 128 + c, o = (size_t)(b * 128 + 124 + t) * 128 + c;
        *(f32x4*)(out + O_KS + o) = ld4(Kb + r); *(f32x4*)(out + O_VS + o) = ld4(Vb + r); }
    for (int i4 = gt; i4 < 128 * 4 * 128; i4 += NGT) { const int c = (i4 & 127) * 4, t = (i4 >> 7) & 3, b = i4 >> 9;
        *(f32x4*)(out + O_PS + (size_t)(b * 15 + 11 + t) * 512 + c) = ld4(UP + (size_t)(MP + b * 4 + t) * 512 + c); }
    for (int i4 = gt; i4 < 8 * 128 * 32; i4 += NGT) { const int i = i4 * 4, c = i & 127, w = (i >> 7) & 127, b = i >> 14; const size_t r = (size_t)(b * SEQ + 1920 + w) * 128 + c;
        *(f32x4*)(out + O_KP + i) = ld4(Kb + r); *(f32x4*)(out + O_VP + i) = ld4(Vb + r); }
    for (int i4 = gt; i4 < 8 * 15 * 128; i4 += NGT) { const int i = i4 * 4, c = i & 511, q = i >> 9, ii = q % 15, b = q / 15;
        *(f32x4*)(out + O_PP + i) = ld4(UP + (size_t)(b * SEQ + 2033 + ii) * 512 + c); }
}

constexpr int VN_STRIDE = 528, VN_BYTES = 128 * VN_STRIDE;
DI void sgu_phase(const KA& a, LAS unsigned char* lds, int tid, int bid, int gw, int NGW, int wave, int lane) {
    unsigned char* ws = a.ws(); const int r32 = lane & 31, hi = lane >> 5;
    bf16_t* U = (bf16_t*)(ws + WS_U); const bf16_t* V1 = (const bf16_t*)(ws + WS_V1); const float* sspv = (const float*)(ws + WS_SSP + 5 * SZ_SSP);
    const float* gv = a.in(17); const float* bsp = a.in(19); const bf16_t* WST = (const bf16_t*)(ws + WS_WST);
    LAS float* rsv = (LAS float*)(lds + VN_BYTES);
    for (int item = bid; item < 512; item += GRID) {
        const int ch = item >> 2, g = item & 3, row0 = ch * 128;
        if (tid < 128) { float pp[16];
#pragma unroll
            for (int p = 0; p < 16; ++p) pp[p] = sspv[(size_t)p * MROWS + row0 + tid];
            float s = 0.f;
#pragma unroll
            for (int p = 0; p < 16; ++p) s += pp[p];
            rsv[tid] = rsqrtf(s * (1.0f / 1024.0f) + EPS); }
        __syncthreads();
        { const int c8 = tid & 31, s0 = tid >> 5;
            const f32x4 g0 = *(const f32x4*)(gv + g * 256 + c8 * 8), g1 = *(const f32x4*)(gv + g * 256 + c8 * 8 + 4);
            u32x4 vv[8];
#pragma unroll
            for (int k = 0; k < 8; ++k) vv[k] = *(const u32x4*)(V1 + (size_t)(row0 + s0 + 16 * k) * DM + g * 256 + c8 * 8);
#pragma unroll
            for (int k = 0; k < 8; ++k) { const u32x4 v = vv[k]; const int s = s0 + 16 * k; const float r = rsv[s];
                u32x4 o; o.x = pk2(bflo(v.x) * r * g0[0], bfhi(v.x) * r * g0[1]); o.y = pk2(bflo(v.y) * r * g0[2], bfhi(v.y) * r * g0[3]);
                o.z = pk2(bflo(v.z) * r * g1[0], bfhi(v.z) * r * g1[1]); o.w = pk2(bflo(v.w) * r * g1[2], bfhi(v.w) * r * g1[3]);
                *(LAS u32x4*)(lds + s * VN_STRIDE + c8 * 16) = o; } }
        bf16x8 wa[4][8];
#pragma unroll
        for (int tt = 0; tt < 4; ++tt)
#pragma unroll
            for (int ks = 0; ks < 8; ++ks) if (16 * ks <= 32 * tt + 31) wa[tt][ks] = *(const bf16x8*)(WST + ((size_t)g * 128 + 32 * tt + r32) * 128 + 16 * ks + 8 * hi);
        __syncthreads();
        f32x16 acc[4] = {{}, {}, {}, {}};
#pragma unroll
        for (int ks = 0; ks < 8; ++ks) {
            bf16x8 bfg;
#pragma unroll
            for (int jj = 0; jj < 8; ++jj) bfg[jj] = *(const LAS short*)(lds + (16 * ks + 8 * hi + jj) * VN_STRIDE + (32 * wave + r32) * 2);
#pragma unroll
            for (int tt = 0; tt < 4; ++tt) if (16 * ks <= 32 * tt + 31) acc[tt] = MFMA32(wa[tt][ks], bfg, acc[tt]);
        }
#pragma unroll
        for (int tt = 0; tt < 4; ++tt)
#pragma unroll
            for (int r = 0; r < 16; ++r) { const int t = 32 * tt + crow(r, hi); const size_t idx = (size_t)(row0 + t) * DM + g * 256 + 32 * wave + r32;
                acc[tt][r] = bf2f(U[idx]) * (acc[tt][r] + bsp[g * 128 + t]); }
#pragma unroll
        for (int tt = 0; tt < 4; ++tt)
#pragma unroll
            for (int r = 0; r < 16; ++r) { const int t = 32 * tt + crow(r, hi); const size_t idx = (size_t)(row0 + t) * DM + g * 256 + 32 * wave + r32;
                U[idx] = f2bf(acc[tt][r]); }
        __syncthreads();
    }
    const float* wsp = a.in(18); float* osv = a.out() + O_SV;
    for (int b = bid; b < DBATCH; b += GRID) {
        float rst[4];
#pragma unroll
        for (int s = 0; s < 4; ++s) { float q = (lane < 16) ? sspv[(size_t)lane * MROWS + MP + b * 4 + s] : 0.f; q = wave_sum(q); rst[s] = rsqrtf(q * (1.0f / 1024.0f) + EPS); }
        for (int cc = 2 * wave; cc < 2 * wave + 2; ++cc) { const int c = cc * 64 + lane, g = c >> 8; const float gc = gv[c]; float vn[4], uu[4], bb[4], ww[4][4];
#pragma unroll
            for (int s = 0; s < 4; ++s) { vn[s] = bf2f(V1[(size_t)(MP + b * 4 + s) * DM + c]); uu[s] = bf2f(U[(size_t)(MP + b * 4 + s) * DM + c]); bb[s] = bsp[g * 128 + s];
#pragma unroll
                for (int t = 0; t < 4; ++t) ww[t][s] = (s <= t) ? wsp[((size_t)g * 128 + t) * 128 + s] : 0.f; }
#pragma unroll
            for (int s = 0; s < 4; ++s) vn[s] = vn[s] * rst[s] * gc;
#pragma unroll
            for (int s = 0; s < 4; ++s) osv[(size_t)(b * 4 + s) * DM + c] = vn[s];
#pragma unroll
            for (int t = 0; t < 4; ++t) { float mx = bb[t];
#pragma unroll
                for (int s = 0; s < 4; ++s) if (s <= t) mx += ww[t][s] * vn[s];
                U[(size_t)(MP + b * 4 + t) * DM + c] = f2bf(uu[t] * mx); } }
    }
}

DI void final_phase(const KA& a, int gw, int NGW, int lane) {
    const float* fg = a.in(7); const bf16_t* XB = (const bf16_t*)(a.ws() + WS_XB); float* out = a.out();
    auto ld = [&](int m, u32x4 (&x)[2]) { const u32x4* xr = (const u32x4*)(XB + (size_t)m * DM) + lane; x[0] = xr[0]; x[1] = xr[64]; };
    auto fin = [&](int m, const u32x4 (&x)[2]) { f32x4 v[4]; float s = 0.f;
#pragma unroll
        for (int j = 0; j < 2; ++j) { v[2 * j] = (f32x4){bflo(x[j].x), bfhi(x[j].x), bflo(x[j].y), bfhi(x[j].y)}; v[2 * j + 1] = (f32x4){bflo(x[j].z), bfhi(x[j].z), bflo(x[j].w), bfhi(x[j].w)}; }
#pragma unroll
        for (int j = 0; j < 4; ++j) s += (v[j].x * v[j].x + v[j].y * v[j].y) + (v[j].z * v[j].z + v[j].w * v[j].w);
        const float r = rsqrtf(wave_sum(s) * (1.0f / DM) + EPS);
#pragma unroll
        for (int j = 0; j < 4; ++j) { const int e = (j >> 1) * 512 + lane * 8 + (j & 1) * 4; const f32x4 gg = *(const f32x4*)(fg + e); *(f32x4*)(out + (size_t)m * DM + e) = v[j] * r * gg; } };
    u32x4 x0[2], x1[2], x2[2], x3[2];
#pragma unroll 1
    for (int m = gw; m < MROWS; m += 4 * NGW) {
        const bool h1 = m + NGW < MROWS, h2 = m + 2 * NGW < MROWS, h3 = m + 3 * NGW < MROWS;
        ld(m, x0); if (h1) ld(m + NGW, x1); if (h2) ld(m + 2 * NGW, x2); if (h3) ld(m + 3 * NGW, x3);
        fin(m, x0); if (h1) fin(m + NGW, x1); if (h2) fin(m + 2 * NGW, x2); if (h3) fin(m + 3 * NGW, x3);
    }
}

struct SideResid {
    const float* in; bf16_t* XB; float* ssp; float s;
    float* Y; const float* gain; float* xs; unsigned* cnt;
    DI void pre(int, int, LAS float*) const {}
    DI void operator()(f32x4 acc, int row, int col, int cb, int lr, int tid, const LAS float*) const {
        const size_t off = (size_t)row * DM + col;
        f32x4 a; if (in) a = *(const f32x4*)(in + off); else { const u32x2 x = *(const u32x2*)(XB + off); a = (f32x4){bflo(x.x), bfhi(x.x), bflo(x.y), bfhi(x.y)}; }
        a = a + acc * s;
        if (Y) {
            float q = (a[0] * a[0] + a[1] * a[1]) + (a[2] * a[2] + a[3] * a[3]);
            q += __shfl_xor(q, 1); q += __shfl_xor(q, 2); q += __shfl_xor(q, 4); q += __shfl_xor(q, 8);
            float* slot = xs + (size_t)(row - MP) * 16; unsigned* c = cnt + 64 * ((row - MP) >> 5);
            if ((tid & 15) == 0) st4_wt(slot + cb, q);
            asm volatile("s_waitcnt vmcnt(0)" ::: "memory"); __syncthreads();
            if (tid == 0) { __hip_atomic_fetch_add(c, 1u, __ATOMIC_RELAXED, __HIP_MEMORY_SCOPE_AGENT); wait_count(c, 16u); }
            __syncthreads();
            const f32x4 p0 = *(const f32x4*)(slot), p1 = *(const f32x4*)(slot + 4), p2 = *(const f32x4*)(slot + 8), p3 = *(const f32x4*)(slot + 12);
            const float tot = ((p0[0] + p0[1]) + (p0[2] + p0[3])) + ((p1[0] + p1[1]) + (p1[2] + p1[3])) + ((p2[0] + p2[1]) + (p2[2] + p2[3])) + ((p3[0] + p3[1]) + (p3[2] + p3[3]));
            *(f32x4*)(Y + off) = a * rsqrtf(tot * (1.0f / DM) + EPS) * *(const f32x4*)(gain + col);
            return;
        }
        u32x2 w; w.x = pk2(a[0], a[1]); w.y = pk2(a[2], a[3]); *(u32x2*)(XB + off) = w;
        float q = (a[0] * a[0] + a[1] * a[1]) + (a[2] * a[2] + a[3] * a[3]);
        q += __shfl_xor(q, 1); q += __shfl_xor(q, 2); q += __shfl_xor(q, 4); q += __shfl_xor(q, 8);
        if ((tid & 15) == 0) ssp[(size_t)cb * MROWS + row] = q;
    }
};
struct SideGeluUV {
    const float* ssp_in; bf16_t *U, *V1; float* ssp;
    DI void pre(int row0, int tid, LAS float* rl) const { if (tid < 32) { float pp[16];
#pragma unroll
            for (int p = 0; p < 16; ++p) pp[p] = ssp_in[(size_t)p * MROWS + row0 + tid];
            float s = 0.f;
#pragma unroll
            for (int p = 0; p < 16; ++p) s += pp[p];
            rl[tid] = rsqrtf(s * (1.0f / DM) + EPS); } }
    DI void operator()(f32x4 acc, int row, int col, int cb, int lr, int tid, const LAS float* rl) const {
        const float r = rl[lr]; f32x4 v; float q = 0.f;
#pragma unroll
        for (int i = 0; i < 4; ++i) { v[i] = gelu_tanh(acc[i] * r); q += v[i] * v[i]; }
        u32x2 w; w.x = pk2(v[0], v[1]); w.y = pk2(v[2], v[3]);
        if (col < 1024) *(u32x2*)(U + (size_t)row * DM + col) = w;
        else { *(u32x2*)(V1 + (size_t)row * DM + col - 1024) = w;
            q += __shfl_xor(q, 1); q += __shfl_xor(q, 2); q += __shfl_xor(q, 4); q += __shfl_xor(q, 8);
            if ((tid & 15) == 0) ssp[(size_t)(cb - 16) * MROWS + row] = q; }
    }
};
constexpr int SG_STRIDE = 528, SG_STAGE = 96 * SG_STRIDE;
template <class SEpi> DI void side_gemm(LAS unsigned char* lds, int tid, int bid, const bf16_t* A, const bf16_t* Bt, int N, int K, const SEpi& E) {
    asm volatile("" : "+v"(tid));
    const int lane = tid & 63, wid = __builtin_amdgcn_readfirstlane(tid >> 6), r32 = lane & 31, hi = lane >> 5;
    const int ncb = N >> 6, npieces = 16 * ncb, nc = K >> 8;
    LAS float* part = (LAS float*)lds + wid * 2048; LAS float* rl = (LAS float*)(lds + 2 * SG_STAGE);
#pragma unroll 1
    for (int p = bid; p < npieces; p += GRID) {
        const int cb = p % ncb, rb = p / ncb, row0 = MP + rb * 32, col0 = cb * 64;
        E.pre(row0, tid, rl);
        const bf16_t* src[6]; int dst[6];
#pragma unroll
        for (int i = 0; i < 6; ++i) { const int u = tid + 512 * i, row = u >> 5, c16 = u & 31;
            src[i] = (row < 32 ? A + (size_t)(row0 + row) * K : Bt + (size_t)(col0 + row - 32) * K) + c16 * 8; dst[i] = row * SG_STRIDE + c16 * 16; }
        u32x4 ra[6], rb2[6];
#define SG_LOAD(R, ch) do { _Pragma("unroll") for (int i = 0; i < 6; ++i) R[i] = *(const u32x4*)(src[i] + (ch) * 256); } while (0)
#define SG_WRITE(R, st) do { _Pragma("unroll") for (int i = 0; i < 6; ++i) *(LAS u32x4*)(lds + (st) * SG_STAGE + dst[i]) = R[i]; } while (0)
#define SG_COMP(st) do { _Pragma("unroll") for (int s2 = 0; s2 < 2; ++s2) { const int koff = (16 * (2 * wid + s2) + 8 * hi) * 2; const LAS unsigned char* sp_ = lds + (st) * SG_STAGE; \
            const bf16x8 a = *(const LAS bf16x8*)(sp_ + r32 * SG_STRIDE + koff), x0 = *(const LAS bf16x8*)(sp_ + (32 + r32) * SG_STRIDE + koff), x1 = *(const LAS bf16x8*)(sp_ + (64 + r32) * SG_STRIDE + koff); \
            c0 = MFMA32(a, x0, c0); c1 = MFMA32(a, x1, c1); } } while (0)
        SG_LOAD(ra, 0); SG_LOAD(rb2, 1);
        SG_WRITE(ra, 0);
        __syncthreads();
        f32x16 c0 = {}, c1 = {};
#pragma unroll 1
        for (int kc = 0; kc < nc; kc += 2) {
            if (kc + 2 < nc) SG_LOAD(ra, kc + 2);
            SG_COMP(0);
            if (kc + 1 < nc) SG_WRITE(rb2, 1);
            __syncthreads();
            if (kc + 1 >= nc) break;
            if (kc + 3 < nc) SG_LOAD(rb2, kc + 3);
            SG_COMP(1);
            if (kc + 2 < nc) SG_WRITE(ra, 0);
            __syncthreads();
        }
#undef SG_LOAD
#undef SG_WRITE
#undef SG_COMP
#pragma unroll
        for (int r = 0; r < 16; ++r) { part[crow(r, hi) * 64 + r32] = c0[r]; part[crow(r, hi) * 64 + 32 + r32] = c1[r]; }
        __syncthreads();
        const int lr = tid >> 4, c4 = (tid & 15) * 4; f32x4 s = {0.f, 0.f, 0.f, 0.f};
#pragma unroll
        for (int w = 0; w < 8; ++w) s = s + *(const LAS f32x4*)((LAS float*)lds + w * 2048 + lr * 64 + c4);
        E(s, row0 + lr, col0 + c4, cb, lr, tid, rl);
        __syncthreads();
    }
}

constexpr int NPHASE = 15;
template <class Epi, bool STRIP = false> DI void run_gemm(LAS unsigned char* lds, const int tid, const int bid, int M, const bf16_t* A, const bf16_t* Bt, int N, int K, const float* ssp, const Epi& E) {
    pg8::Gemm g{A, Bt, M, N, K}; pg8::Order S; S.init(M, N, GRID, bid); S.ssp = ssp; S.rs = (LAS float*)(lds + RS_OFF);
    pg8::gemm_phase<Epi, pg8::Order, true, true, STRIP>(lds, g, S, E, tid);
}

__global__ void __launch_bounds__(512, 2) mk_fwd(Args args) {
    extern __shared__ __attribute__((aligned(16))) unsigned char lds_raw[];
    LAS unsigned char* lds0 = (LAS unsigned char*)lds_raw;
    constexpr int NGW = GRID * 8;
    unsigned* ctl = (unsigned*)(args.ws + WS_CTL);
    volatile LAS unsigned* MISC = (volatile LAS unsigned*)(lds0 + MISC_OFF);
    for (int u = threadIdx.x; u < 256; u += 512) ((LAS unsigned*)(lds0 + MISC_OFF))[u] = 0u;
    __syncthreads();
    XcdBarrier bar; bar.bar = ctl + CW_BAR; bar.x = 0; bar.st = nullptr;
    if (!MK_PER_PHASE) bar = xcd_barrier_post(ctl + CW_BAR, MISC + 8);
    const int lo = args.ph_lo, hi = args.ph_hi;
#if defined(REP_PH)
    int rep_left = 1;
#endif
#pragma unroll 1
    for (int ph = lo; ph < hi; ++ph) {
        int tid = threadIdx.x; asm volatile("" : "+v"(tid));
        const int lane = tid & 63, wave = __builtin_amdgcn_readfirstlane(tid >> 6);
        LAS unsigned char* lds = lds0; asm volatile("" : "+s"(lds));
        int bid = blockIdx.x; asm volatile("" : "+s"(bid)); const int gw = bid * 8 + wave;
        bar.st = (volatile LAS unsigned*)(lds + MISC_OFF) + 8;
        KA ka; ka.kp = (const CAS char*)__builtin_amdgcn_kernarg_segment_ptr(); asm volatile("" : "+s"(ka.kp));
        unsigned char* ws = ka.ws(); float* X = ka.out(); bf16_t* XB = (bf16_t*)(ws + WS_XB); bf16_t* ACT = (bf16_t*)(ws + WS_ACT);
        if (ph == 0 && (PHM & 1)) prologue(ka, lds, gw, NGW, wave, lane);
        else if ((ph == 1 || ph == 6 || ph == 8 || ph == 13) && (PHM & 2)) {
            const int lh = ph == 1 ? 0 : ph == 6 ? 1 : ph == 8 ? 2 : 3, si = ph == 1 ? 0 : ph == 6 ? 2 : ph == 8 ? 3 : 6;
            run_gemm(lds, tid, bid, MROWS, XB, (const bf16_t*)(ws + WS_WGU + (size_t)lh * SZ_WGU), NGU, DM, (const float*)(ws + WS_SSP + (size_t)si * SZ_SSP), EpiSwiGLU{ACT});
            if ((ph == 1 || ph == 6) && bid >= 172) convert_set(ka, lds, ph == 1 ? 1 : 3, (bid - 172) * 8 + wave, 84 * 8, wave, lane);
            if (ph == 8 && bid >= 172) state_copies(ka, (bid - 172) * 512 + tid, 84 * 512);
        } else if ((ph == 2 || ph == 7 || ph == 9 || ph == 14 || ph == 5 || ph == 12) && (PHM & 4)) {
            const bool isd = !(ph == 5 || ph == 12);
            const int lh = ph == 2 ? 0 : ph == 7 ? 1 : ph == 9 ? 2 : 3;
            const int so = ph == 2 ? 1 : ph == 5 ? 2 : ph == 7 ? 3 : ph == 9 ? 4 : ph == 12 ? 6 : 7;
            const bf16_t* A = isd ? ACT : (ph == 5 ? (const bf16_t*)(ws + WS_CAT) : (const bf16_t*)(ws + WS_U));
            const bf16_t* Bt = isd ? (const bf16_t*)(ws + WS_WD + (size_t)lh * SZ_WD) : (ph == 5 ? (const bf16_t*)(ws + WS_WOUT0) : (const bf16_t*)(ws + WS_WOUT1));
            const float* ilo = nullptr; const float* ihi = nullptr;
            float* sspo = (float*)(ws + WS_SSP + (size_t)so * SZ_SSP);
            const bool fin = ph == 14; float* fx = (float*)(ws + WS_SSP + 7 * SZ_SSP); unsigned* fc = (unsigned*)(ws + WS_CTL) + CW_FIN;
            if (fin) { run_gemm(lds, tid, bid, MP, A, Bt, DM, FF, nullptr, EpiFinal{XB, 0.5f, X, ka.in(7), fx, fc});
                side_gemm(lds, tid, bid, A, Bt, DM, FF, SideResid{ihi, XB, sspo, 0.5f, X, ka.in(7), fx + (size_t)MP * 4, fc + 64 * 64}); }
            else run_gemm<EpiResid, true>(lds, tid, bid, MP, A, Bt, DM, isd ? FF : DM, nullptr, EpiResid{ilo, ihi, XB, sspo, isd ? 0.5f : 1.0f});
        } else if (ph == 3 && (PHM & 8)) { run_gemm(lds, tid, bid, MROWS, XB, (const bf16_t*)(ws + WS_WIN0), NIN0, DM, (const float*)(ws + WS_SSP + 1 * SZ_SSP), EpiProj0{(bf16_t*)(ws + WS_Q), (bf16_t*)(ws + WS_K), (bf16_t*)(ws + WS_V), (bf16_t*)(ws + WS_UP)});
            if (bid >= 74) convert_set(ka, lds, 2, (bid - 74) * 8 + wave, 182 * 8, wave, lane); }
        else if (ph == 4 && (PHM & 16)) mix0_phase(ka, lds, tid, bid, gw, NGW, wave, lane);
        else if (ph == 10 && (PHM & 32)) { const float* sspi = (const float*)(ws + WS_SSP + 4 * SZ_SSP); float* sspo = (float*)(ws + WS_SSP + 5 * SZ_SSP);
            run_gemm(lds, tid, bid, MP, XB, (const bf16_t*)(ws + WS_WIN1), NIN1, DM, sspi, EpiGeluUV{(bf16_t*)(ws + WS_U), (bf16_t*)(ws + WS_V1), sspo});
            side_gemm(lds, tid, bid, XB, (const bf16_t*)(ws + WS_WIN1), NIN1, DM, SideGeluUV{sspi, (bf16_t*)(ws + WS_U), (bf16_t*)(ws + WS_V1), sspo}); }
        else if (ph == 11 && (PHM & 64)) sgu_phase(ka, lds, tid, bid, gw, NGW, wave, lane);
        else if (ph == 15 && (PHM & 128)) final_phase(ka, gw, NGW, lane);
#if defined(REP_PH)
        if (ph == REP_PH && rep_left > 0) { --rep_left; --ph; xcd_barrier(bar); continue; }
#endif
        if (ph + 1 < hi) xcd_barrier(bar);
    }
}

extern "C" void kernel_launch(void* const* d_in, const int* in_sizes, int n_in, void* d_out, int out_size, void* d_ws, size_t ws_size, hipStream_t stream) {
    static int grid = 0;
    if (grid == 0) {
        if (n_in != 21 || (size_t)out_size != O_END || ws_size < WS_END) { fprintf(stderr, "kernel_launch: unexpected shapes (n_in %d out %d ws %zu)\n", n_in, out_size, ws_size); grid = -1; return; }
        int dev = 0, cus = 0, per_cu = 0;
        if (hipGetDevice(&dev) != hipSuccess || hipDeviceGetAttribute(&cus, hipDeviceAttributeMultiprocessorCount, dev) != hipSuccess) { grid = -1; return; }
        if (hipFuncSetAttribute((const void*)mk_fwd, hipFuncAttributeMaxDynamicSharedMemorySize, LDS_BYTES) != hipSuccess) { fprintf(stderr, "kernel_launch: hipFuncSetAttribute failed\n"); grid = -1; return; }
        if (hipOccupancyMaxActiveBlocksPerMultiprocessor(&per_cu, (const void*)mk_fwd, 512, LDS_BYTES) != hipSuccess || per_cu < 1) { fprintf(stderr, "kernel_launch: occupancy query reports %d\n", per_cu); }
        (void)hipGetLastError();
        if (cus < GRID) fprintf(stderr, "kernel_launch: %d CUs < %d: the grid cannot be resident\n", cus, GRID);
        grid = GRID;
    }
    if (grid < 0) return;
    (void)hipMemsetAsync((char*)d_ws + WS_CTL + (size_t)CW_BAR * 4, 0, (size_t)(CW_FIN + 80 * 64 - CW_BAR) * 4, stream);
    Args a{};
    for (int i = 0; i < 21; ++i) a.in[i] = (const float*)d_in[i];
    a.out = (float*)d_out; a.ws = (unsigned char*)d_ws;
#if MK_PER_PHASE
    for (int p = 0; p < NPHASE; ++p) { a.ph_lo = p; a.ph_hi = p + 1; hipLaunchKernelGGL(mk_fwd, dim3(grid), dim3(512), LDS_BYTES, stream, a); }
#else
    a.ph_lo = 0; a.ph_hi = NPHASE;
    hipLaunchKernelGGL(mk_fwd, dim3(grid), dim3(512), LDS_BYTES, stream, a);
#endif
}
```

Before: 1.294 ms.

## Fold side GEMMs into strip path, add DPP reductions, nontemporal stores, retune grouping

The separate side_gemm passes for the final and GELU-UV phases are removed. Those GEMMs now run through the STRIP path of the main persistent GEMM, with merged or preloaded epilogues and per-unit strip RMS scaling computed in rs_all. Wave reductions move from shfl_xor to ds_swizzle plus permlane32_swap. Several output copies switch to single-pass nontemporal stores, the m0 setup for LDS staging becomes a single s_add, and the tile group size WGM drops from 8 to 4. Together these aim to cut extra GEMM tails, shuffle latency and cache pollution, at the cost of more complex epilogues and more barrier-counter space.

```diff
diff --git a/kernel.hip b/kernel.hip
--- a/kernel.hip
+++ b/kernel.hip
@@ -58,6 +58,11 @@
 DI float bfhi(unsigned w) { return __uint_as_float(w & 0xffff0000u); }
 DI float bf2f(bf16_t b) { return __uint_as_float((unsigned)b << 16); }
 DI bf16_t f2bf(float f) { return (bf16_t)(pk2(f, 0.f) & 0xffffu); }
+typedef __amdgpu_buffer_rsrc_t rsrc_t;
+DI rsrc_t mk_rsrc(const void* p) { return __builtin_amdgcn_make_buffer_rsrc((void*)p, 0, 0x7fffffff, 0x00020000); }
+DI void bst16(rsrc_t r, unsigned off, u32x4 v) { __builtin_amdgcn_raw_buffer_store_b128(v, r, off, 0, 0); }
+DI void bst16w(rsrc_t r, unsigned off, u32x4 v, bool wt) { if (wt) __builtin_amdgcn_raw_buffer_store_b128(v, r, off, 0, 16); else __builtin_amdgcn_raw_buffer_store_b128(v, r, off, 0, 0); }
+DI u32x4 bld16(rsrc_t r, unsigned off) { return __builtin_amdgcn_raw_buffer_load_b128(r, off, 0, 0); }
 DI void st4_wt(float* p, float v) { asm volatile("global_store_dword %0, %1, off sc1\n\ts_nop 1" :: "v"(p), "v"(v) : "memory"); }
 DI void wait_count(unsigned* c, unsigned need) {
     for (unsigned sp = 0; __hip_atomic_load(c, __ATOMIC_RELAXED, __HIP_MEMORY_SCOPE_AGENT) < need && sp < (1u << 18); ++sp) __builtin_amdgcn_s_sleep(2);
@@ -65,14 +70,18 @@
     asm volatile("s_waitcnt vmcnt(0)" ::: "memory");
 }
 DI float fexp(float x) { return __builtin_amdgcn_exp2f(x * LOG2E); }
+template <int M> DI float shx(float v) { return __builtin_bit_cast(float, __builtin_amdgcn_ds_swizzle(__builtin_bit_cast(int, v), (M << 10) | 0x1F)); }
+DI float add32(float v) { const auto r = __builtin_amdgcn_permlane32_swap(__builtin_bit_cast(unsigned, v), __builtin_bit_cast(unsigned, v), false, false);
+    return __builtin_bit_cast(float, (unsigned)r[0]) + __builtin_bit_cast(float, (unsigned)r[1]); }
+DI float max32(float v) { const auto r = __builtin_amdgcn_permlane32_swap(__builtin_bit_cast(unsigned, v), __builtin_bit_cast(unsigned, v), false, false);
+    return fmaxf(__builtin_bit_cast(float, (unsigned)r[0]), __builtin_bit_cast(float, (unsigned)r[1])); }
 DI float wave_sum(float v) {
-#pragma unroll
-    for (int o = 1; o < 64; o <<= 1) v += __shfl_xor(v, o);
+    v += shx<1>(v); v += shx<2>(v); v += shx<4>(v); v += shx<8>(v); v += shx<16>(v); v = add32(v);
     return v;
 }
 
 namespace pg8 {
-constexpr int BM = 256, BK = 64, HALF = 128, HTB = HALF * BK * 2, STAGE_BYTES = 8 * HTB, NXCD = 8, WGM = 8;
+constexpr int BM = 256, BK = 64, HALF = 128, HTB = HALF * BK * 2, STAGE_BYTES = 8 * HTB, NXCD = 8, WGM = 4;
 __host__ __device__ __forceinline__ int lds_byte(int r, int c) { const int st = (r >> 4) * 2 + (c >> 5), rr = r & 15, cc = c & 31, ob = rr * 64 + cc * 2; return st * 1024 + (ob ^ (((ob >> 9) & 1) << 5)); }
 __host__ __device__ __forceinline__ void stage_rc(int b, int& R, int& C) { const int st = b / 1024, sb = b % 1024, swz = sb ^ (((sb >> 9) & 1) << 5); R = (st >> 1) * 16 + swz / 64; C = (st & 1) * 32 + (swz % 64) / 2; }
 __host__ __device__ __forceinline__ int perm32(int rho) { const int n = rho >> 4, i = rho & 15; return 8 * (i >> 2) + 4 * n + (i & 3); }
@@ -82,7 +91,8 @@
 
 struct Order {
     int nM, nN, nwg, G, c;
-    const float* ssp; LAS float* rs;
+    int pst = MROWS;
+    const float* ssp; LAS float* rs; bool strip = false;
     DI void init(int M, int N, int G_, int c_) { nM = M / BM; nN = N / BM; nwg = nM * nN; G = G_; c = c_; }
     DI bool next(int i, Unit& u) const {
         const long L = (long)i * G + c; if (L >= nwg) return false;
@@ -94,13 +104,19 @@
         if (ssp) { const int row = tid >> 1, half = tid & 1; float s[6];
             float pv[6][8];
 #pragma unroll
-            for (int i = 0; i < 6; ++i) { Unit u; if (!next(i, u)) next(0, u); const float* p = ssp + (size_t)(8 * half) * MROWS + u.pm * BM + row;
-#pragma unroll
-                for (int k = 0; k < 8; ++k) pv[i][k] = p[(size_t)k * MROWS]; }
+            for (int i = 0; i < 6; ++i) { Unit u; if (!next(i, u)) next(0, u); const float* p = ssp + (size_t)(8 * half) * pst + u.pm * BM + row;
+#pragma unroll
+                for (int k = 0; k < 8; ++k) pv[i][k] = p[(size_t)k * pst]; }
 #pragma unroll
             for (int i = 0; i < 6; ++i) s[i] = ((pv[i][0] + pv[i][1]) + (pv[i][2] + pv[i][3])) + ((pv[i][4] + pv[i][5]) + (pv[i][6] + pv[i][7]));
 #pragma unroll
-            for (int i = 0; i < 6; ++i) { float t = s[i]; t += __shfl_xor(t, 1); if (!half) rs[i * 256 + row] = rsqrtf(t * (1.0f / DM) + EPS); } }
+            for (int i = 0; i < 6; ++i) { float t = s[i]; t += shx<1>(t); if (!half) rs[i * 256 + row] = rsqrtf(t * (1.0f / DM) + EPS); }
+            if (strip && tid < 32) { Unit u; if (!next(tid >> 4, u)) next(0, u); const float* p = ssp + MP + (u.pm >> 1) * 16 + (tid & 15); float pp[16], t = 0.f;
+#pragma unroll
+                for (int k = 0; k < 16; ++k) pp[k] = p[(size_t)k * MROWS];
+#pragma unroll
+                for (int k = 0; k < 16; ++k) t += pp[k];
+                rs[1024 + tid] = rsqrtf(t * (1.0f / DM) + EPS); } }
     }
     DI void a_ready(const Unit& u, int slot, int tid) const {
         if (ssp) {
@@ -109,7 +125,7 @@
             float s = 0.f;
 #pragma unroll
             for (int k = 0; k < 8; ++k) s += p[(size_t)k * MROWS];
-            s += __shfl_xor(s, 1);
+            s += shx<1>(s);
             if (!half) rs[slot * 256 + row] = rsqrtf(s * (1.0f / DM) + EPS);
         }
     }
@@ -128,20 +144,19 @@
     const size_t kstep = (size_t)(BK * 2);
     const size_t hstep = (size_t)HALF * K * 2;
     const size_t tstep = 2 * hstep;
-    const unsigned ldsw = (unsigned)wid * 1024u;
+    const unsigned ldsw = (unsigned)wid * 1024u; const unsigned ldsm0 = (unsigned)(size_t)(lds + ldsw);
     const int aoff = lds_byte(wr * 64 + fr, fq * 8), boff = lds_byte(wc * 32 + fr, fq * 8) + 4 * HTB;
 #define PG8_SA(b, h) (((b) * 2 + (h)) * HTB)
 #define PG8_SB(b, h) ((4 + (b) * 2 + (h)) * HTB)
-#define PG8_STAGE(bufoff, gbase, voff) do { _Pragma("unroll") for (int _i = 0; _i < 2; ++_i) { \
-        asm volatile("s_mov_b32 m0, %1\n\ts_nop 0\n\tglobal_load_lds_dwordx4 %0, %2" \
-                     :: "v"((voff)[_i]), "s"((unsigned)(size_t)(lds + (bufoff) + ldsw + _i * 8192)), "s"((const char*)(gbase)) : "memory"); } } while (0)
+#define PG8_STAGE(bufoff, gbase, voff) do { \
+        asm volatile("s_add_i32 m0, %1, %3\n\ts_nop 0\n\tglobal_load_lds_dwordx4 %0, %2" :: "v"((voff)[0]), "s"(ldsm0), "s"((const char*)(gbase)), "n"(bufoff) : "memory", "scc"); \
+        asm volatile("s_add_i32 m0, %1, %3\n\ts_nop 0\n\tglobal_load_lds_dwordx4 %0, %2" :: "v"((voff)[1]), "s"(ldsm0), "s"((const char*)(gbase)), "n"((bufoff) + 8192) : "memory", "scc"); } while (0)
 #define PG8_LDA(dst, b, h) do { _Pragma("unroll") for (int m = 0; m < 4; ++m) _Pragma("unroll") for (int k = 0; k < 2; ++k) dst[m][k] = *(const LAS bf16x8*)(lds + PG8_SA(b, h) + aoff + m * 2048 + k * 1024); } while (0)
 #define PG8_LDB(dst, b, h) do { _Pragma("unroll") for (int n = 0; n < 2; ++n) _Pragma("unroll") for (int k = 0; k < 2; ++k) dst[n][k] = *(const LAS bf16x8*)(lds + (PG8_SB(b, h) - 4 * HTB) + boff + n * 2048 + k * 1024); } while (0)
 #define PG8_MMA(ai, bj, At, Bt) do { __builtin_amdgcn_s_setprio(1); _Pragma("unroll") for (int m = 0; m < 4; ++m) _Pragma("unroll") for (int n = 0; n < 2; ++n) _Pragma("unroll") for (int k = 0; k < 2; ++k) \
         acc[ai][bj][m][n] = __builtin_amdgcn_mfma_f32_16x16x32_bf16(Bt[n][k], At[m][k], acc[ai][bj][m][n], 0, 0, 0); __builtin_amdgcn_s_setprio(0); } while (0)
 #define PG8_WAIT_V(n) asm volatile("s_waitcnt vmcnt(" #n ")" ::: "memory")
 #define PG8_WAIT_L(n) asm volatile("s_waitcnt lgkmcnt(" #n ")" ::: "memory")
-#define PG8_WAIT_L0 do { __builtin_amdgcn_s_waitcnt(0xC07F); asm volatile("" ::: "memory"); } while (0)
 #define PG8_BAR __builtin_amdgcn_s_barrier()
 #define PG8_SCHED __builtin_amdgcn_sched_barrier(0)
     Unit cur, nxt; int ui = 0;
@@ -162,17 +177,19 @@
 #define PG8_SSTG(stg, gsrc) asm volatile("s_mov_b32 m0, %1\n\ts_nop 0\n\tglobal_load_lds_dwordx4 %0, %2" :: "v"(voffA[0]), "s"((unsigned)(size_t)(lds + STRIP_OFF + ((stg) + shi) * 2048 + (wid & 1) * 1024)), \
         "s"((gsrc) + (size_t)shi * kstep - (size_t)((wid >> 1) * 16) * K * 2) : "memory")
 #define PG8_LDS(stg, k) As = *(const LAS bf16x8*)(lds + STRIP_OFF + (stg) * 2048 + (aoff - wr * 8192) + (k) * 1024)
-#define PG8_SMMA(k) do { __builtin_amdgcn_s_setprio(1); if (cur.pm & 1) { _Pragma("unroll") for (int n = 0; n < 2; ++n) accS[n] = __builtin_amdgcn_mfma_f32_16x16x32_bf16(B1[n][k], As, accS[n], 0, 0, 0); } \
-        else { _Pragma("unroll") for (int n = 0; n < 2; ++n) accS[n] = __builtin_amdgcn_mfma_f32_16x16x32_bf16(B0[n][k], As, accS[n], 0, 0, 0); } __builtin_amdgcn_s_setprio(0); } while (0)
+#define PG8_SMMA(k) do { __builtin_amdgcn_s_setprio(1); _Pragma("unroll") for (int n = 0; n < 2; ++n) accS[n] = __builtin_amdgcn_mfma_f32_16x16x32_bf16(B0[n][k], As, accS[n], 0, 0, 0); __builtin_amdgcn_s_setprio(0); } while (0)
+    u32x4 xS = {0u, 0u, 0u, 0u};
     if constexpr (STRIP) {
+        xS = E.strip_pre(cur, wr, wc, fr, fq);
         sA = (const char*)g.A + ((size_t)MP + (size_t)(cur.pm >> 1) * 16) * K * 2;
         PG8_SSTG(0, sA); }
+    size_t hsw = (STRIP && (cur.pm & 1)) ? hstep : 0;
     if constexpr (SP2) {
-        PG8_STAGE(PG8_SB(0, 0), cB, voffB); PG8_STAGE(PG8_SB(0, 1), cB + hstep, voffB); PG8_STAGE(PG8_SA(0, 0), cA, voffA); PG8_STAGE(PG8_SA(0, 1), cA + hstep, voffA);
+        PG8_STAGE(PG8_SB(0, 0), cB + hsw, voffB); PG8_STAGE(PG8_SB(0, 1), cB + (hstep - hsw), voffB); PG8_STAGE(PG8_SA(0, 0), cA, voffA); PG8_STAGE(PG8_SA(0, 1), cA + hstep, voffA);
         S.rs_all(tid);
         if (wr == 1) PG8_BAR;
         PG8_WAIT_V(2); PG8_BAR;
-        PG8_STAGE(PG8_SB(1, 0), cB + kstep, voffB); PG8_STAGE(PG8_SA(1, 0), cA + kstep, voffA); PG8_STAGE(PG8_SB(1, 1), cB + hstep + kstep, voffB);
+        PG8_STAGE(PG8_SB(1, 0), cB + hsw + kstep, voffB); PG8_STAGE(PG8_SA(1, 0), cA + kstep, voffA); PG8_STAGE(PG8_SB(1, 1), cB + (hstep - hsw) + kstep, voffB);
         PG8_WAIT_V(6); PG8_BAR;
     } else {
         S.a_ready(cur, 0, tid);
@@ -186,6 +203,7 @@
         const bool has_next = S.next(ui + 1, nxt);
         const char* nA = has_next ? (const char*)g.A + (size_t)nxt.pm * tstep : cA; const char* nB = has_next ? (const char*)g.Bt + (size_t)nxt.pn * tstep : cB;
         const char* nsA = (STRIP && has_next) ? (const char*)g.A + ((size_t)MP + (size_t)(nxt.pm >> 1) * 16) * K * 2 : sA;
+        const size_t nhsw = (STRIP && has_next) ? ((nxt.pm & 1) ? hstep : 0) : hsw;
         for (int t = 0; t < nt; t += 2) {
             const bool last = (t == nt - 2);
             const char* a1 = cA + (size_t)(t + 1) * kstep;
@@ -193,24 +211,25 @@
             const char* a3 = a2 + kstep; const char* b3 = b2 + kstep;
             if constexpr (SP2 && STRIP) {
             const char* s2 = last ? nsA : sA + (size_t)(t + 2) * kstep;
+            const size_t hs2 = last ? nhsw : hsw; const char* b2l = b2 + hs2; const char* b2h = b2 + (hstep - hs2); const char* b3l = b2l + kstep; const char* b3h = b2h + kstep;
             PG8_LDB(B0, 0, 0); PG8_LDB(B1, 0, 1); PG8_SCHED; PG8_LDA(At, 0, 0); if (wr == 0) PG8_LDS(2 * sp, 0); PG8_STAGE(PG8_SA(1, 1), a1 + hstep, voffA);
-            PG8_WAIT_V(8); PG8_WAIT_L0; PG8_BAR; PG8_MMA(0, 0, At, B0); PG8_MMA(0, 1, At, B1); if (wr == 0) PG8_SMMA(0); PG8_BAR; PG8_SCHED;
-            PG8_LDA(At, 0, 1); if (wr == 0) PG8_LDS(2 * sp, 1); PG8_SSTG(2 * (sp ^ 1), s2); PG8_STAGE(PG8_SB(0, 0), b2, voffB); PG8_STAGE(PG8_SB(0, 1), b2 + hstep, voffB); PG8_STAGE(PG8_SA(0, 0), a2, voffA);
-            PG8_WAIT_V(9); PG8_WAIT_L0; PG8_BAR; PG8_MMA(1, 0, At, B0); PG8_MMA(1, 1, At, B1); if (wr == 0) PG8_SMMA(1); PG8_BAR; PG8_SCHED;
+            PG8_WAIT_V(8); PG8_WAIT_L(0); PG8_BAR; PG8_MMA(0, 0, At, B0); PG8_MMA(0, 1, At, B1); if (wr == 0) PG8_SMMA(0); PG8_BAR; PG8_SCHED;
+            PG8_LDA(At, 0, 1); if (wr == 0) PG8_LDS(2 * sp, 1); PG8_SSTG(2 * (sp ^ 1), s2); PG8_STAGE(PG8_SB(0, 0), b2l, voffB); PG8_STAGE(PG8_SB(0, 1), b2h, voffB); PG8_STAGE(PG8_SA(0, 0), a2, voffA);
+            PG8_WAIT_V(9); PG8_WAIT_L(0); PG8_BAR; PG8_MMA(1, 0, At, B0); PG8_MMA(1, 1, At, B1); if (wr == 0) PG8_SMMA(1); PG8_BAR; PG8_SCHED;
             PG8_LDB(B0, 1, 0); PG8_LDB(B1, 1, 1); PG8_SCHED; PG8_LDA(At, 1, 0); if (wr == 0) PG8_LDS(2 * sp + 1, 0); PG8_STAGE(PG8_SA(0, 1), a2 + hstep, voffA);
-            PG8_WAIT_V(9); PG8_WAIT_L0; PG8_BAR; PG8_MMA(0, 0, At, B0); PG8_MMA(0, 1, At, B1); if (wr == 0) PG8_SMMA(0); PG8_BAR; PG8_SCHED;
-            PG8_LDA(At, 1, 1); if (wr == 0) PG8_LDS(2 * sp + 1, 1); PG8_STAGE(PG8_SB(1, 0), b3, voffB); PG8_STAGE(PG8_SB(1, 1), b3 + hstep, voffB); PG8_STAGE(PG8_SA(1, 0), a3, voffA);
-            PG8_WAIT_V(8); PG8_WAIT_L0; PG8_BAR; PG8_MMA(1, 0, At, B0); PG8_MMA(1, 1, At, B1); if (wr == 0) PG8_SMMA(1); PG8_BAR; PG8_SCHED;
+            PG8_WAIT_V(9); PG8_WAIT_L(0); PG8_BAR; PG8_MMA(0, 0, At, B0); PG8_MMA(0, 1, At, B1); if (wr == 0) PG8_SMMA(0); PG8_BAR; PG8_SCHED;
+            PG8_LDA(At, 1, 1); if (wr == 0) PG8_LDS(2 * sp + 1, 1); PG8_STAGE(PG8_SB(1, 0), b3l, voffB); PG8_STAGE(PG8_SB(1, 1), b3h, voffB); PG8_STAGE(PG8_SA(1, 0), a3, voffA);
+            PG8_WAIT_V(8); PG8_WAIT_L(0); PG8_BAR; PG8_MMA(1, 0, At, B0); PG8_MMA(1, 1, At, B1); if (wr == 0) PG8_SMMA(1); PG8_BAR; PG8_SCHED;
             sp ^= 1;
             } else if constexpr (SP2) {
             PG8_LDB(B0, 0, 0); PG8_LDB(B1, 0, 1); PG8_SCHED; PG8_LDA(At, 0, 0); PG8_STAGE(PG8_SA(1, 1), a1 + hstep, voffA);
-            PG8_WAIT_V(8); PG8_WAIT_L0; PG8_BAR; PG8_MMA(0, 0, At, B0); PG8_MMA(0, 1, At, B1); PG8_BAR; PG8_SCHED;
+            PG8_WAIT_V(8); PG8_WAIT_L(0); PG8_BAR; PG8_MMA(0, 0, At, B0); PG8_MMA(0, 1, At, B1); PG8_BAR; PG8_SCHED;
             PG8_LDA(At, 0, 1); PG8_STAGE(PG8_SB(0, 0), b2, voffB); PG8_STAGE(PG8_SB(0, 1), b2 + hstep, voffB); PG8_STAGE(PG8_SA(0, 0), a2, voffA);
-            PG8_WAIT_V(8); PG8_WAIT_L0; PG8_BAR; PG8_MMA(1, 0, At, B0); PG8_MMA(1, 1, At, B1); PG8_BAR; PG8_SCHED;
+            PG8_WAIT_V(8); PG8_WAIT_L(0); PG8_BAR; PG8_MMA(1, 0, At, B0); PG8_MMA(1, 1, At, B1); PG8_BAR; PG8_SCHED;
             PG8_LDB(B0, 1, 0); PG8_LDB(B1, 1, 1); PG8_SCHED; PG8_LDA(At, 1, 0); PG8_STAGE(PG8_SA(0, 1), a2 + hstep, voffA);
-            PG8_WAIT_V(8); PG8_WAIT_L0; PG8_BAR; PG8_MMA(0, 0, At, B0); PG8_MMA(0, 1, At, B1); PG8_BAR; PG8_SCHED;
+            PG8_WAIT_V(8); PG8_WAIT_L(0); PG8_BAR; PG8_MMA(0, 0, At, B0); PG8_MMA(0, 1, At, B1); PG8_BAR; PG8_SCHED;
             PG8_LDA(At, 1, 1); PG8_STAGE(PG8_SB(1, 0), b3, voffB); PG8_STAGE(PG8_SB(1, 1), b3 + hstep, voffB); PG8_STAGE(PG8_SA(1, 0), a3, voffA);
-            PG8_WAIT_V(8); PG8_WAIT_L0; PG8_BAR; PG8_MMA(1, 0, At, B0); PG8_MMA(1, 1, At, B1); PG8_BAR; PG8_SCHED;
+            PG8_WAIT_V(8); PG8_WAIT_L(0); PG8_BAR; PG8_MMA(1, 0, At, B0); PG8_MMA(1, 1, At, B1); PG8_BAR; PG8_SCHED;
             } else {
             PG8_LDB(B0, 0, 0); PG8_SCHED; PG8_LDA(At, 0, 0); PG8_STAGE(PG8_SA(1, 1), a1 + hstep, voffA);
             PG8_WAIT_L(8); PG8_BAR; PG8_WAIT_L(0); PG8_MMA(0, 0, At, B0); PG8_BAR; PG8_SCHED;
@@ -231,8 +250,16 @@
             }
         }
         if constexpr (ALIGN_EPI) { if (wr == 0) PG8_BAR; }
-        if constexpr (STRIP) { E.strip(accS, cur, (LAS float*)(lds + RS_OFF), wr, wc, fr, fq); accS[0] = accS[1] = (f32x4){0.f, 0.f, 0.f, 0.f}; sA = nsA; }
-        E(acc, cur, (const LAS float*)(S.rs + ui * 256), wr, wc, fr, fq);
+        if constexpr (STRIP && Epi::MERGED) { E.both(acc, accS, xS, cur, (LAS float*)(lds + RS_OFF + 5120), (LAS float*)(S.rs + ui * 256), wr, wc, fr, fq); break; }
+        else if constexpr (STRIP && Epi::PRELOAD) {
+            u32x4 xr[2][4][2]; E.preload(xr, cur, wr, wc, fr, fq);
+            if constexpr (STRIP) { E.strip(accS, xS, cur, (LAS float*)(lds + RS_OFF + 5120), (const LAS float*)(S.rs + 1024 + ui * 16), wr, wc, fr, fq); accS[0] = accS[1] = (f32x4){0.f, 0.f, 0.f, 0.f}; sA = nsA; if (has_next) xS = E.strip_pre(nxt, wr, wc, fr, fq); }
+            E.run2(acc, xr, cur, wr, wc, fr, fq, !has_next);
+        }
+        else {
+        if constexpr (STRIP) { E.strip(accS, xS, cur, (LAS float*)(lds + RS_OFF + 5120), (const LAS float*)(S.rs + 1024 + ui * 16), wr, wc, fr, fq); accS[0] = accS[1] = (f32x4){0.f, 0.f, 0.f, 0.f}; sA = nsA; if (has_next) xS = E.strip_pre(nxt, wr, wc, fr, fq); }
+        E(acc, cur, (const LAS float*)(S.rs + ui * 256), wr, wc, fr, fq, !has_next);
+        }
         if (!has_next) break;
 #pragma unroll
         for (int a = 0; a < 2; ++a)
@@ -242,7 +269,7 @@
                 for (int m = 0; m < 4; ++m)
 #pragma unroll
                     for (int n = 0; n < 2; ++n) acc[a][b][m][n] = (f32x4){0.f, 0.f, 0.f, 0.f};
-        cur = nxt; cA = nA; cB = nB; ++ui;
+        cur = nxt; cA = nA; cB = nB; hsw = nhsw; ++ui;
         if constexpr (ALIGN_EPI) { if (wr == 1) PG8_BAR; }
     }
     PG8_WAIT_V(0);
@@ -259,7 +286,6 @@
 #undef PG8_MMA
 #undef PG8_WAIT_V
 #undef PG8_WAIT_L
-#undef PG8_WAIT_L0
 #undef PG8_BAR
 #undef PG8_SCHED
 }
@@ -267,9 +293,11 @@
 using pg8::Unit;
 
 struct EpiSwiGLU {
+    static constexpr bool PRELOAD = false;
+    static constexpr bool MERGED = false;
     bf16_t* O;
-    DI void operator()(f32x4 (&acc)[2][2][4][2], const Unit& u, const LAS float* rs, int wr, int wc, int fr, int fq) const {
-        const int col0 = u.pn * 128 + wc * 32 + 8 * fq;
+    DI void operator()(f32x4 (&acc)[2][2][4][2], const Unit& u, const LAS float* rs, int wr, int wc, int fr, int fq, bool wt = false) const {
+        const int col0 = u.pn * 128 + wc * 32 + 8 * fq; const rsrc_t ro = mk_rsrc(O);
 #pragma unroll
         for (int ai = 0; ai < 2; ++ai)
 #pragma unroll
@@ -286,23 +314,34 @@
                         const f32x2 sg = (f32x2){__builtin_amdgcn_rcpf(d.x), __builtin_amdgcn_rcpf(d.y)} * rr;
                         o[n * 2 + h] = (g * uu) * sg; }
                 u32x4 w; w.x = pk2(o[0].x, o[0].y); w.y = pk2(o[1].x, o[1].y); w.z = pk2(o[2].x, o[2].y); w.w = pk2(o[3].x, o[3].y);
-                *(u32x4*)(O + (size_t)(u.pm * 256 + rl) * FF + col0) = w;
+                bst16w(ro, __umul24(u.pm * 256 + rl, FF * 2) + col0 * 2, w, wt);
             }
     }
 };
 struct EpiResid {
+    static constexpr bool PRELOAD = true;
+    static constexpr bool MERGED = false;
     const float* in_lo; const float* in_hi;
     bf16_t* XB; float* ssp; float s;
-    DI void operator()(f32x4 (&acc)[2][2][4][2], const Unit& u, const LAS float* rs, int wr, int wc, int fr, int fq) const { run(acc, u, wr, wc, fr, fq); }
-    DI void run(const f32x4 (&acc)[2][2][4][2], const Unit& u, int wr, int wc, int fr, int fq) const {
+    DI void operator()(f32x4 (&acc)[2][2][4][2], const Unit& u, const LAS float* rs, int wr, int wc, int fr, int fq, bool wt = false) const { run(acc, u, wr, wc, fr, fq, wt); }
+    DI void preload(u32x4 (&xr)[2][4][2], const Unit& u, int wr, int wc, int fr, int fq) const {
+        asm volatile("" : "+v"(fr), "+v"(fq));
+        const rsrc_t rx = mk_rsrc(XB); const int sw = u.pm & 1;
+#pragma unroll
+        for (int ai = 0; ai < 2; ++ai)
+#pragma unroll
+            for (int m = 0; m < 4; ++m)
+#pragma unroll
+                for (int bj = 0; bj < 2; ++bj)
+                    xr[ai][m][bj] = bld16(rx, (unsigned)(u.pm * 256 + ai * 128 + wr * 64 + m * 16 + fr) * (DM * 2) + (u.pn * 256 + (bj ^ sw) * 128 + wc * 32 + 8 * fq) * 2);
+    }
+    DI void run(const f32x4 (&acc)[2][2][4][2], const Unit& u, int wr, int wc, int fr, int fq, bool wt = false) const {
         u32x4 xr[2][4][2];
-#pragma unroll
-        for (int ai = 0; ai < 2; ++ai)
-#pragma unroll
-            for (int m = 0; m < 4; ++m)
-#pragma unroll
-                for (int bj = 0; bj < 2; ++bj)
-                    xr[ai][m][bj] = *(const u32x4*)(XB + (size_t)(u.pm * 256 + ai * 128 + wr * 64 + m * 16 + fr) * DM + u.pn * 256 + bj * 128 + wc * 32 + 8 * fq);
+        preload(xr, u, wr, wc, fr, fq);
+        run2(acc, xr, u, wr, wc, fr, fq, wt); }
+    DI void run2(const f32x4 (&acc)[2][2][4][2], const u32x4 (&xr)[2][4][2], const Unit& u, int wr, int wc, int fr, int fq, bool wt) const {
+        const rsrc_t rx = mk_rsrc(XB);
+        const int sw = u.pm & 1;
         asm volatile("" ::: "memory");
 #pragma unroll
         for (int ai = 0; ai < 2; ++ai) {
@@ -311,30 +350,33 @@
                 const int row = u.pm * 256 + ai * 128 + wr * 64 + m * 16 + fr; f32x2 q2 = {0.f, 0.f};
 #pragma unroll
                 for (int bj = 0; bj < 2; ++bj) {
-                    const size_t off = (size_t)row * DM + u.pn * 256 + bj * 128 + wc * 32 + 8 * fq; const u32x4 x = xr[ai][m][bj];
+                    const size_t off = (size_t)row * DM + u.pn * 256 + (bj ^ sw) * 128 + wc * 32 + 8 * fq; const u32x4 x = xr[ai][m][bj];
                     const f32x4 a = (f32x4){bflo(x.x), bfhi(x.x), bflo(x.y), bfhi(x.y)} + acc[ai][bj][m][0] * s, b = (f32x4){bflo(x.z), bfhi(x.z), bflo(x.w), bfhi(x.w)} + acc[ai][bj][m][1] * s;
                     u32x4 w; w.x = pk2(a[0], a[1]); w.y = pk2(a[2], a[3]); w.z = pk2(b[0], b[1]); w.w = pk2(b[2], b[3]);
-                    *(u32x4*)(XB + off) = w;
+                    bst16w(rx, (unsigned)off * 2u, w, wt);
                     const f32x2 a0 = {a[0], a[1]}, a1 = {a[2], a[3]}, b0 = {b[0], b[1]}, b1 = {b[2], b[3]};
                     q2 = q2 + a0 * a0; q2 = q2 + a1 * a1; q2 = q2 + b0 * b0; q2 = q2 + b1 * b1;
                 }
-                float q = q2.x + q2.y; q += __shfl_xor(q, 16); q += __shfl_xor(q, 32);
+                float q = q2.x + q2.y; q += shx<16>(q); q = add32(q);
                 if (fq == 0) ssp[(size_t)(u.pn * 4 + wc) * MROWS + row] = q;
             }
         }
         asm volatile("" ::: "memory");
     }
-    DI void strip(const f32x4 (&accS)[2], const Unit& u, LAS float* ls, int wr, int wc, int fr, int fq) const {
+    DI u32x4 strip_pre(const Unit& u, int wr, int wc, int fr, int fq) const {
+        u32x4 x = {0u, 0u, 0u, 0u};
+        if (wr == 0) x = *(const u32x4*)(XB + (size_t)(MP + (u.pm >> 1) * 16 + fr) * DM + u.pn * 256 + (u.pm & 1) * 128 + wc * 32 + 8 * fq);
+        return x; }
+    DI void strip(const f32x4 (&accS)[2], const u32x4 x, const Unit& u, LAS float* ls, const LAS float*, int wr, int wc, int fr, int fq) const {
         asm volatile("" : "+v"(fr), "+v"(fq));
         const int row = MP + (u.pm >> 1) * 16 + fr, bj = u.pm & 1;
         if (wr == 0) {
             const size_t off = (size_t)row * DM + u.pn * 256 + bj * 128 + wc * 32 + 8 * fq;
-            const u32x4 x = *(const u32x4*)(XB + off);
             const f32x4 a = (f32x4){bflo(x.x), bfhi(x.x), bflo(x.y), bfhi(x.y)} + accS[0] * s, b = (f32x4){bflo(x.z), bfhi(x.z), bflo(x.w), bfhi(x.w)} + accS[1] * s;
             u32x4 w; w.x = pk2(a[0], a[1]); w.y = pk2(a[2], a[3]); w.z = pk2(b[0], b[1]); w.w = pk2(b[2], b[3]);
             *(u32x4*)(XB + off) = w;
             float q = (a[0] * a[0] + a[1] * a[1]) + (a[2] * a[2] + a[3] * a[3]) + (b[0] * b[0] + b[1] * b[1]) + (b[2] * b[2] + b[3] * b[3]);
-            q += __shfl_xor(q, 16); q += __shfl_xor(q, 32);
+            q += shx<16>(q); q = add32(q);
             if (fq == 0) ls[fr * 4 + wc] = q;
         }
         asm volatile("s_waitcnt lgkmcnt(0)" ::: "memory"); __builtin_amdgcn_s_barrier(); asm volatile("" ::: "memory");
@@ -344,8 +386,71 @@
     }
 };
 struct EpiFinal {
+    static constexpr bool PRELOAD = false;
     bf16_t* XB; float s; float* Y; const float* gain; float* xs; unsigned* cnt;
-    DI void operator()(f32x4 (&acc)[2][2][4][2], const Unit& u, const LAS float* rs, int wr, int wc, int fr, int fq) const { run_final(acc, u, (LAS float*)rs, wr, wc, fr, fq); }
+    static constexpr bool MERGED = true;
+    DI void both(f32x4 (&acc)[2][2][4][2], const f32x4 (&accS)[2], const u32x4 x, const Unit& u, LAS float* lsS, LAS float* ls, int wr, int wc, int fr, int fq) const {
+        asm volatile("" : "+v"(fr), "+v"(fq));
+        const int tid = (wr * 4 + wc) * 64 + fq * 16 + fr, rb = u.pm >> 1, bjS = u.pm & 1, rowS = MP + rb * 16 + fr, colS = u.pn * 256 + bjS * 128 + wc * 32 + 8 * fq;
+        float* xs2 = xs + (size_t)MP * 4; unsigned* cS = cnt + 64 * (64 + rb); unsigned* cT = cnt + 64 * u.pm;
+        f32x4 a = {0.f, 0.f, 0.f, 0.f}, b = a;
+        if (wr == 0) {
+            a = (f32x4){bflo(x.x), bfhi(x.x), bflo(x.y), bfhi(x.y)} + accS[0] * s; b = (f32x4){bflo(x.z), bfhi(x.z), bflo(x.w), bfhi(x.w)} + accS[1] * s;
+            float q = (a[0] * a[0] + a[1] * a[1]) + (a[2] * a[2] + a[3] * a[3]) + (b[0] * b[0] + b[1] * b[1]) + (b[2] * b[2] + b[3] * b[3]);
+            q += shx<16>(q); q = add32(q);
+            if (fq == 0) lsS[fr * 4 + wc] = q;
+        }
+        u32x4 xr[2][4][2];
+#pragma unroll
+        for (int ai = 0; ai < 2; ++ai)
+#pragma unroll
+            for (int m = 0; m < 4; ++m)
+#pragma unroll
+                for (int bj = 0; bj < 2; ++bj) xr[ai][m][bj] = *(const u32x4*)(XB + (size_t)(u.pm * 256 + ai * 128 + wr * 64 + m * 16 + fr) * DM + u.pn * 256 + (bj ^ (u.pm & 1)) * 128 + wc * 32 + 8 * fq);
+        asm volatile("" ::: "memory");
+#pragma unroll
+        for (int ai = 0; ai < 2; ++ai) {
+#pragma unroll
+            for (int m = 0; m < 4; ++m) { float q = 0.f;
+#pragma unroll
+                for (int bj = 0; bj < 2; ++bj) { const u32x4 xx = xr[ai][m][bj];
+                    const f32x4 ta = (f32x4){bflo(xx.x), bfhi(xx.x), bflo(xx.y), bfhi(xx.y)} + acc[ai][bj][m][0] * s, tb = (f32x4){bflo(xx.z), bfhi(xx.z), bflo(xx.w), bfhi(xx.w)} + acc[ai][bj][m][1] * s;
+                    acc[ai][bj][m][0] = ta; acc[ai][bj][m][1] = tb;
+                    q += (ta[0] * ta[0] + ta[1] * ta[1]) + (ta[2] * ta[2] + ta[3] * ta[3]) + (tb[0] * tb[0] + tb[1] * tb[1]) + (tb[2] * tb[2] + tb[3] * tb[3]); }
+                q += shx<16>(q); q = add32(q);
+                if (fq == 0) ls[(ai * 128 + wr * 64 + m * 16 + fr) * 4 + wc] = q; }
+        }
+        asm volatile("s_waitcnt lgkmcnt(0)" ::: "memory"); __builtin_amdgcn_s_barrier(); asm volatile("" ::: "memory");
+        if (tid < 256) { const float p = (ls[tid * 4] + ls[tid * 4 + 1]) + (ls[tid * 4 + 2] + ls[tid * 4 + 3]); st4_wt(xs + (size_t)(u.pm * 256 + tid) * 4 + u.pn, p); }
+        if (wr == 0 && wc == 0 && fq < 2) st4_wt(xs2 + (size_t)(rowS - MP) * 16 + u.pn * 4 + bjS * 2 + fq, lsS[fr * 4 + 2 * fq] + lsS[fr * 4 + 2 * fq + 1]);
+        asm volatile("s_waitcnt vmcnt(0) lgkmcnt(0)" ::: "memory"); __builtin_amdgcn_s_barrier(); asm volatile("" ::: "memory");
+        if (tid == 0) { __hip_atomic_fetch_add(cT, 1u, __ATOMIC_RELAXED, __HIP_MEMORY_SCOPE_AGENT); __hip_atomic_fetch_add(cS, 1u, __ATOMIC_RELAXED, __HIP_MEMORY_SCOPE_AGENT);
+            for (unsigned sp = 0; __hip_atomic_load(cT, __ATOMIC_RELAXED, __HIP_MEMORY_SCOPE_AGENT) < 4u && sp < (1u << 18); ++sp) __builtin_amdgcn_s_sleep(2);
+            for (unsigned sp = 0; __hip_atomic_load(cS, __ATOMIC_RELAXED, __HIP_MEMORY_SCOPE_AGENT) < 8u && sp < (1u << 18); ++sp) __builtin_amdgcn_s_sleep(2);
+            __builtin_amdgcn_fence(__ATOMIC_ACQUIRE, "agent"); asm volatile("s_waitcnt vmcnt(0)" ::: "memory"); }
+        asm volatile("" ::: "memory"); __builtin_amdgcn_s_barrier(); asm volatile("" ::: "memory");
+        f32x4 gn[2][2], gS[2];
+#pragma unroll
+        for (int bj = 0; bj < 2; ++bj) { const int col = u.pn * 256 + (bj ^ (u.pm & 1)) * 128 + wc * 32 + 8 * fq; gn[bj][0] = *(const f32x4*)(gain + col); gn[bj][1] = *(const f32x4*)(gain + col + 4); }
+        gS[0] = *(const f32x4*)(gain + colS); gS[1] = *(const f32x4*)(gain + colS + 4);
+        float rS = 0.f;
+        if (tid < 256) { const f32x4 p4 = *(const f32x4*)(xs + (size_t)(u.pm * 256 + tid) * 4);
+            const float* sl = xs2 + (size_t)(rowS - MP) * 16;
+            const f32x4 p0 = *(const f32x4*)(sl), p1 = *(const f32x4*)(sl + 4), p2 = *(const f32x4*)(sl + 8), p3 = *(const f32x4*)(sl + 12);
+            ls[1024 + tid] = rsqrtf(((p4[0] + p4[1]) + (p4[2] + p4[3])) * (1.0f / DM) + EPS);
+            const float tot = ((p0[0] + p0[1]) + (p0[2] + p0[3])) + ((p1[0] + p1[1]) + (p1[2] + p1[3])) + ((p2[0] + p2[1]) + (p2[2] + p2[3])) + ((p3[0] + p3[1]) + (p3[2] + p3[3]));
+            rS = rsqrtf(tot * (1.0f / DM) + EPS); }
+        asm volatile("s_waitcnt vmcnt(0) lgkmcnt(0)" ::: "memory"); __builtin_amdgcn_s_barrier(); asm volatile("" ::: "memory");
+#pragma unroll
+        for (int ai = 0; ai < 2; ++ai)
+#pragma unroll
+            for (int m = 0; m < 4; ++m) { const int rl = ai * 128 + wr * 64 + m * 16 + fr; const float r = ls[1024 + rl];
+#pragma unroll
+                for (int bj = 0; bj < 2; ++bj) { const int col = u.pn * 256 + (bj ^ (u.pm & 1)) * 128 + wc * 32 + 8 * fq; const size_t off = (size_t)(u.pm * 256 + rl) * DM + col;
+                    *(f32x4*)(Y + off) = acc[ai][bj][m][0] * r * gn[bj][0]; *(f32x4*)(Y + off + 4) = acc[ai][bj][m][1] * r * gn[bj][1]; } }
+        if (wr == 0) { *(f32x4*)(Y + (size_t)rowS * DM + colS) = a * rS * gS[0]; *(f32x4*)(Y + (size_t)rowS * DM + colS + 4) = b * rS * gS[1]; }
+    }
+    DI void operator()(f32x4 (&acc)[2][2][4][2], const Unit& u, const LAS float* rs, int wr, int wc, int fr, int fq, bool = false) const { run_final(acc, u, (LAS float*)rs, wr, wc, fr, fq); }
     DI void run_final(f32x4 (&acc)[2][2][4][2], const Unit& u, LAS float* ls, int wr, int wc, int fr, int fq) const {
         const int tid = (wr * 4 + wc) * 64 + fq * 16 + fr;
 #pragma unroll
@@ -353,13 +458,13 @@
 #pragma unroll
             for (int m = 0; m < 4; ++m) { float q = 0.f; u32x4 xin[2];
 #pragma unroll
-                for (int bj = 0; bj < 2; ++bj) xin[bj] = *(const u32x4*)(XB + (size_t)(u.pm * 256 + ai * 128 + wr * 64 + m * 16 + fr) * DM + u.pn * 256 + bj * 128 + wc * 32 + 8 * fq);
+                for (int bj = 0; bj < 2; ++bj) xin[bj] = *(const u32x4*)(XB + (size_t)(u.pm * 256 + ai * 128 + wr * 64 + m * 16 + fr) * DM + u.pn * 256 + (bj ^ (u.pm & 1)) * 128 + wc * 32 + 8 * fq);
 #pragma unroll
                 for (int bj = 0; bj < 2; ++bj) { const u32x4 x = xin[bj];
                     const f32x4 a = (f32x4){bflo(x.x), bfhi(x.x), bflo(x.y), bfhi(x.y)} + acc[ai][bj][m][0] * s, b = (f32x4){bflo(x.z), bfhi(x.z), bflo(x.w), bfhi(x.w)} + acc[ai][bj][m][1] * s;
                     acc[ai][bj][m][0] = a; acc[ai][bj][m][1] = b;
                     q += (a[0] * a[0] + a[1] * a[1]) + (a[2] * a[2] + a[3] * a[3]) + (b[0] * b[0] + b[1] * b[1]) + (b[2] * b[2] + b[3] * b[3]); }
-                q += __shfl_xor(q, 16); q += __shfl_xor(q, 32);
+                q += shx<16>(q); q = add32(q);
                 if (fq == 0) ls[(ai * 128 + wr * 64 + m * 16 + fr) * 4 + wc] = q; }
         }
         asm volatile("s_waitcnt lgkmcnt(0)" ::: "memory"); __builtin_amdgcn_s_barrier(); asm volatile("" ::: "memory");
@@ -367,6 +472,9 @@
         asm volatile("s_waitcnt vmcnt(0) lgkmcnt(0)" ::: "memory"); __builtin_amdgcn_s_barrier(); asm volatile("" ::: "memory");
         if (tid == 0) { __hip_atomic_fetch_add(cnt + 64 * u.pm, 1u, __ATOMIC_RELAXED, __HIP_MEMORY_SCOPE_AGENT); wait_count(cnt + 64 * u.pm, 4u); }
         asm volatile("" ::: "memory"); __builtin_amdgcn_s_barrier(); asm volatile("" ::: "memory");
+        f32x4 gn[2][2];
+#pragma unroll
+        for (int bj = 0; bj < 2; ++bj) { const int col = u.pn * 256 + (bj ^ (u.pm & 1)) * 128 + wc * 32 + 8 * fq; gn[bj][0] = *(const f32x4*)(gain + col); gn[bj][1] = *(const f32x4*)(gain + col + 4); }
         if (tid < 256) { const f32x4 p4 = *(const f32x4*)(xs + (size_t)(u.pm * 256 + tid) * 4); ls[1024 + tid] = rsqrtf(((p4[0] + p4[1]) + (p4[2] + p4[3])) * (1.0f / DM) + EPS); }
         asm volatile("s_waitcnt vmcnt(0) lgkmcnt(0)" ::: "memory"); __builtin_amdgcn_s_barrier(); asm volatile("" ::: "memory");
 #pragma unroll
@@ -374,13 +482,43 @@
 #pragma unroll
             for (int m = 0; m < 4; ++m) { const int rl = ai * 128 + wr * 64 + m * 16 + fr; const float r = ls[1024 + rl];
 #pragma unroll
-                for (int bj = 0; bj < 2; ++bj) { const int col = u.pn * 256 + bj * 128 + wc * 32 + 8 * fq; const size_t off = (size_t)(u.pm * 256 + rl) * DM + col;
-                    *(f32x4*)(Y + off) = acc[ai][bj][m][0] * r * *(const f32x4*)(gain + col); *(f32x4*)(Y + off + 4) = acc[ai][bj][m][1] * r * *(const f32x4*)(gain + col + 4); } }
+                for (int bj = 0; bj < 2; ++bj) { const int col = u.pn * 256 + (bj ^ (u.pm & 1)) * 128 + wc * 32 + 8 * fq; const size_t off = (size_t)(u.pm * 256 + rl) * DM + col;
+                    *(f32x4*)(Y + off) = acc[ai][bj][m][0] * r * gn[bj][0]; *(f32x4*)(Y + off + 4) = acc[ai][bj][m][1] * r * gn[bj][1]; } }
+    }
+    DI u32x4 strip_pre(const Unit& u, int wr, int wc, int fr, int fq) const {
+        u32x4 x = {0u, 0u, 0u, 0u};
+        if (wr == 0) x = *(const u32x4*)(XB + (size_t)(MP + (u.pm >> 1) * 16 + fr) * DM + u.pn * 256 + (u.pm & 1) * 128 + wc * 32 + 8 * fq);
+        return x; }
+    DI void strip(const f32x4 (&accS)[2], const u32x4 x, const Unit& u, LAS float* ls, const LAS float*, int wr, int wc, int fr, int fq) const {
+        asm volatile("" : "+v"(fr), "+v"(fq));
+        const int tid = (wr * 4 + wc) * 64 + fq * 16 + fr, rb = u.pm >> 1, bj = u.pm & 1, row = MP + rb * 16 + fr, col = u.pn * 256 + bj * 128 + wc * 32 + 8 * fq;
+        float* xs2 = xs + (size_t)MP * 4; unsigned* c = cnt + 64 * (64 + rb);
+        f32x4 a = {0.f, 0.f, 0.f, 0.f}, b = a;
+        if (wr == 0) {
+            a = (f32x4){bflo(x.x), bfhi(x.x), bflo(x.y), bfhi(x.y)} + accS[0] * s; b = (f32x4){bflo(x.z), bfhi(x.z), bflo(x.w), bfhi(x.w)} + accS[1] * s;
+            float q = (a[0] * a[0] + a[1] * a[1]) + (a[2] * a[2] + a[3] * a[3]) + (b[0] * b[0] + b[1] * b[1]) + (b[2] * b[2] + b[3] * b[3]);
+            q += shx<16>(q); q = add32(q);
+            if (fq == 0) ls[fr * 4 + wc] = q;
+        }
+        asm volatile("s_waitcnt lgkmcnt(0)" ::: "memory"); __builtin_amdgcn_s_barrier(); asm volatile("" ::: "memory");
+        if (wr == 0 && wc == 0 && fq < 2) st4_wt(xs2 + (size_t)(row - MP) * 16 + u.pn * 4 + bj * 2 + fq, ls[fr * 4 + 2 * fq] + ls[fr * 4 + 2 * fq + 1]);
+        asm volatile("s_waitcnt vmcnt(0) lgkmcnt(0)" ::: "memory"); __builtin_amdgcn_s_barrier(); asm volatile("" ::: "memory");
+        if (tid == 0) { __hip_atomic_fetch_add(c, 1u, __ATOMIC_RELAXED, __HIP_MEMORY_SCOPE_AGENT); wait_count(c, 8u); }
+        asm volatile("" ::: "memory"); __builtin_amdgcn_s_barrier(); asm volatile("" ::: "memory");
+        if (wr == 0) {
+            const float* sl = xs2 + (size_t)(row - MP) * 16;
+            const f32x4 p0 = *(const f32x4*)(sl), p1 = *(const f32x4*)(sl + 4), p2 = *(const f32x4*)(sl + 8), p3 = *(const f32x4*)(sl + 12);
+            const float tot = ((p0[0] + p0[1]) + (p0[2] + p0[3])) + ((p1[0] + p1[1]) + (p1[2] + p1[3])) + ((p2[0] + p2[1]) + (p2[2] + p2[3])) + ((p3[0] + p3[1]) + (p3[2] + p3[3]));
+            const float r = rsqrtf(tot * (1.0f / DM) + EPS);
+            *(f32x4*)(Y + (size_t)row * DM + col) = a * r * *(const f32x4*)(gain + col); *(f32x4*)(Y + (size_t)row * DM + col + 4) = b * r * *(const f32x4*)(gain + col + 4);
+        }
     }
 };
 struct EpiProj0 {
+    static constexpr bool PRELOAD = false;
+    static constexpr bool MERGED = false;
     bf16_t *Q, *K, *V, *UP;
-    DI void operator()(f32x4 (&acc)[2][2][4][2], const Unit& u, const LAS float* rs, int wr, int wc, int fr, int fq) const {
+    DI void operator()(f32x4 (&acc)[2][2][4][2], const Unit& u, const LAS float* rs, int wr, int wc, int fr, int fq, bool wt = false) const {
 #pragma unroll
         for (int bj = 0; bj < 2; ++bj) {
             bf16_t* base; int pitch, c0; float sc = 1.f;
@@ -395,7 +533,7 @@
                     const int rl = ai * 128 + wr * 64 + m * 16 + fr; const float r = rs[rl] * sc;
                     const f32x4 a = acc[ai][bj][m][0] * r, b = acc[ai][bj][m][1] * r;
                     u32x4 w; w.x = pk2(a[0], a[1]); w.y = pk2(a[2], a[3]); w.z = pk2(b[0], b[1]); w.w = pk2(b[2], b[3]);
-                    *(u32x4*)(base + (size_t)(u.pm * 256 + rl) * pitch + c0) = w;
+                    bst16w(mk_rsrc(base), (unsigned)(u.pm * 256 + rl) * (unsigned)(pitch * 2) + (unsigned)(c0 * 2), w, wt);
                 }
         }
     }
@@ -403,8 +541,10 @@
 constexpr float GELU_A = -1.5957691216057308f * LOG2E, GELU_B = GELU_A * 0.044715f;
 DI float gelu_tanh(float x) { const float u2 = 1.5957691216057308f * (x + 0.044715f * x * x * x); return x * __builtin_amdgcn_rcpf(1.0f + __builtin_amdgcn_exp2f(-u2 * LOG2E)); }
 struct EpiGeluUV {
+    static constexpr bool PRELOAD = false;
+    static constexpr bool MERGED = false;
     bf16_t *U, *V1; float* ssp;
-    DI void operator()(f32x4 (&acc)[2][2][4][2], const Unit& u, const LAS float* rs, int wr, int wc, int fr, int fq) const {
+    DI void operator()(f32x4 (&acc)[2][2][4][2], const Unit& u, const LAS float* rs, int wr, int wc, int fr, int fq, bool wt = false) const {
         const bool isv = u.pn >= 4; bf16_t* base = isv ? V1 : U; const int pc = (isv ? u.pn - 4 : u.pn) * 256;
 #pragma unroll
         for (int ai = 0; ai < 2; ++ai)
@@ -425,10 +565,34 @@
 #pragma unroll
                     for (int p = 0; p < 4; ++p) { o[p] = xx[p] * dd[p]; q2 = q2 + o[p] * o[p]; }
                     u32x4 w; w.x = pk2(o[0].x, o[0].y); w.y = pk2(o[1].x, o[1].y); w.z = pk2(o[2].x, o[2].y); w.w = pk2(o[3].x, o[3].y);
-                    *(u32x4*)(base + (size_t)row * DM + pc + bj * 128 + wc * 32 + 8 * fq) = w;
+                    bst16w(mk_rsrc(base), (unsigned)row * (DM * 2) + (unsigned)((pc + (bj ^ (u.pm & 1)) * 128 + wc * 32 + 8 * fq) * 2), w, wt);
                 }
-                if (isv) { float q = q2.x + q2.y; q += __shfl_xor(q, 16); q += __shfl_xor(q, 32); if (fq == 0) ssp[(size_t)((u.pn - 4) * 4 + wc) * MROWS + row] = q; }
+                if (isv) { float q = q2.x + q2.y; q += shx<16>(q); q = add32(q); if (fq == 0) ssp[(size_t)((u.pn - 4) * 4 + wc) * MROWS + row] = q; }
             }
+    }
+    DI u32x4 strip_pre(const Unit&, int, int, int, int) const { return (u32x4){0u, 0u, 0u, 0u}; }
+    DI void strip(const f32x4 (&accS)[2], const u32x4, const Unit& u, LAS float* ls, const LAS float* rsS, int wr, int wc, int fr, int fq) const {
+        asm volatile("" : "+v"(fr), "+v"(fq));
+        const int row = MP + (u.pm >> 1) * 16 + fr, bj = u.pm & 1; const bool isv = u.pn >= 4; bf16_t* base = isv ? V1 : U; const int pc = (isv ? u.pn - 4 : u.pn) * 256;
+        if (wr == 0) {
+            const float r = rsS[fr]; f32x2 o[4], xx[4], ww[4], dd[4], q2 = {0.f, 0.f};
+#pragma unroll
+            for (int p = 0; p < 4; ++p) { xx[p] = (f32x2){accS[p >> 1][2 * (p & 1)], accS[p >> 1][2 * (p & 1) + 1]} * r; ww[p] = xx[p] * ((xx[p] * xx[p]) * GELU_B + GELU_A); }
+#pragma unroll
+            for (int p = 0; p < 4; ++p) dd[p] = (f32x2){__builtin_amdgcn_exp2f(ww[p].x), __builtin_amdgcn_exp2f(ww[p].y)};
+#pragma unroll
+            for (int p = 0; p < 4; ++p) dd[p] = dd[p] + 1.0f;
+#pragma unroll
+            for (int p = 0; p < 4; ++p) dd[p] = (f32x2){__builtin_amdgcn_rcpf(dd[p].x), __builtin_amdgcn_rcpf(dd[p].y)};
+#pragma unroll
+            for (int p = 0; p < 4; ++p) { o[p] = xx[p] * dd[p]; q2 = q2 + o[p] * o[p]; }
+            u32x4 w; w.x = pk2(o[0].x, o[0].y); w.y = pk2(o[1].x, o[1].y); w.z = pk2(o[2].x, o[2].y); w.w = pk2(o[3].x, o[3].y);
+            *(u32x4*)(base + (size_t)row * DM + pc + bj * 128 + wc * 32 + 8 * fq) = w;
+            float q = q2.x + q2.y; q += shx<16>(q); q = add32(q);
+            if (fq == 0) ls[fr * 4 + wc] = q;
+        }
+        asm volatile("s_waitcnt lgkmcnt(0)" ::: "memory"); __builtin_amdgcn_s_barrier(); asm volatile("" ::: "memory");
+        if (isv && wr == 0 && wc == 0 && fq < 2) ssp[(size_t)((u.pn - 4) * 4 + bj * 2 + fq) * MROWS + row] = ls[fr * 4 + 2 * fq] + ls[fr * 4 + 2 * fq + 1];
     }
 };
 
@@ -497,11 +661,11 @@
 DI void tr_load(const TrD& d, int lane, f32x4 (&v)[8], float (&g)[8]) {
     const int nblk = d.N / 32, kb = d.item / nblk, nb = d.item % nblk, k0 = 64 * kb, n0 = 32 * nb, kr = lane >> 3, n4 = (lane & 7) * 4;
 #pragma unroll
-    for (int i = 0; i < 8; ++i) v[i] = *(const f32x4*)(d.W + (size_t)(k0 + 8 * i + kr) * d.N + n0 + n4);
+    for (int i = 0; i < 8; ++i) v[i] = __builtin_nontemporal_load((const f32x4*)(d.W + (size_t)(k0 + 8 * i + kr) * d.N + n0 + n4));
 #pragma unroll
     for (int i = 0; i < 8; ++i) g[i] = d.gain ? d.gain[k0 + 8 * i + kr] : 1.0f;
 }
-DI void tr_finish(const TrD& d, LAS float* scr, int lane, const f32x4 (&v)[8], const float (&g)[8]) {
+DI void tr_finish(const TrD& d, LAS float* scr, int lane, const f32x4 (&v)[8], const float (&g)[8], bool wt) {
     const int nblk = d.N / 32, kb = d.item / nblk, nb = d.item % nblk, k0 = 64 * kb, n0 = 32 * nb, kr = lane >> 3, n4 = (lane & 7) * 4;
 #pragma unroll
     for (int i = 0; i < 8; ++i) { LAS float* p = scr + (8 * i + kr) * 33 + n4; p[0] = v[i][0] * g[i]; p[1] = v[i][1] * g[i]; p[2] = v[i][2] * g[i]; p[3] = v[i][3] * g[i]; }
@@ -511,7 +675,7 @@
     for (int j = 0; j < 4; ++j) { const int n = (lane >> 3) + 8 * j; const LAS float* s = scr + (8 * c) * 33 + n;
         u32x4 o; o.x = pk2(s[0 * 33], s[1 * 33]); o.y = pk2(s[2 * 33], s[3 * 33]); o.z = pk2(s[4 * 33], s[5 * 33]); o.w = pk2(s[6 * 33], s[7 * 33]);
         const int ng = n0 + n; const int row = d.mode == 0 ? ng : ((ng >> 7) * 256 + (ng & 127) + (d.mode == 2 ? 128 : 0));
-        *(u32x4*)(d.WT + (size_t)row * d.K + k0 + 8 * c) = o; }
+        bst16w(mk_rsrc(d.WT), (unsigned)((row * d.K + k0 + 8 * c) * 2), o, wt); }
     asm volatile("s_waitcnt lgkmcnt(0)" ::: "memory");
 }
 
@@ -560,11 +724,11 @@
         for (; it < total; it += 2 * nww) {
             const bool has1 = it + nww < total;
             if (has1) { d1 = decode(it + nww); tr_load(d1, lane, vb, gb); }
-            tr_finish(d0, scr, lane, va, ga);
+            tr_finish(d0, scr, lane, va, ga, true);
             if (!has1) break;
             const bool has2 = it + 2 * nww < total;
             if (has2) { d0 = decode(it + 2 * nww); tr_load(d0, lane, va, ga); }
-            tr_finish(d1, scr, lane, vb, gb);
+            tr_finish(d1, scr, lane, vb, gb, true);
             if (!has2) break;
         }
     }
@@ -582,21 +746,22 @@
     {   const float* xp = a.in(0); const float* xs = a.in(1) - (size_t)MP * DM;
         auto ldrow = [&](int m, f32x4 (&v)[4]) { const f32x4* xr = (const f32x4*)((m < MP ? xp : xs) + (size_t)m * DM) + lane;
 #pragma unroll
-            for (int j = 0; j < 4; ++j) v[j] = xr[64 * j]; };
+            for (int j = 0; j < 4; ++j) v[j] = __builtin_nontemporal_load(&xr[64 * j]); };
         auto fin = [&](int m, const f32x4 (&v)[4]) { float s = 0.f;
 #pragma unroll
             for (int j = 0; j < 4; ++j) s += (v[j].x * v[j].x + v[j].y * v[j].y) + (v[j].z * v[j].z + v[j].w * v[j].w);
             s = wave_sum(s);
-            u32x2* o8 = (u32x2*)(XB + (size_t)m * DM) + lane;
-#pragma unroll
-            for (int j = 0; j < 4; ++j) { u32x2 w; w.x = pk2(v[j].x, v[j].y); w.y = pk2(v[j].z, v[j].w); o8[64 * j] = w; }
-            if (lane < 16) ssp0[(size_t)lane * MROWS + m] = lane == 0 ? s : 0.f; };
-        f32x4 v0[4], v1[4], v2[4], v3[4];
+            const rsrc_t rxb = mk_rsrc(XB); const unsigned o8 = (unsigned)m * (DM * 2) + (unsigned)lane * 8u;
+#pragma unroll
+            for (int j = 0; j < 4; ++j) { u32x2 w; w.x = pk2(v[j].x, v[j].y); w.y = pk2(v[j].z, v[j].w); __builtin_amdgcn_raw_buffer_store_b64(w, rxb, o8 + 512u * j, 0, 16); }
+            if (lane == 0) ssp0[m] = s * 0.0625f; };
+        f32x4 v0[4], v1[4], v2[4], v3[4], v4[4];
+        static_assert(MROWS == 8 * GRID * 8 + GRID * 2, "prologue row split");
 #pragma unroll 1
-        for (int m = gw; m < MROWS; m += 4 * NGW) {
-            const bool h1 = m + NGW < MROWS, h2 = m + 2 * NGW < MROWS, h3 = m + 3 * NGW < MROWS;
-            ldrow(m, v0); if (h1) ldrow(m + NGW, v1); if (h2) ldrow(m + 2 * NGW, v2); if (h3) ldrow(m + 3 * NGW, v3);
-            fin(m, v0); if (h1) fin(m + NGW, v1); if (h2) fin(m + 2 * NGW, v2); if (h3) fin(m + 3 * NGW, v3);
+        for (int m = gw; m < 8 * NGW; m += 4 * NGW) {
+            const bool ex = m >= 4 * NGW && gw >= 6 * GRID; const int mx = 8 * NGW + (gw - 6 * GRID);
+            ldrow(m, v0); ldrow(m + NGW, v1); ldrow(m + 2 * NGW, v2); ldrow(m + 3 * NGW, v3); if (ex) ldrow(mx, v4);
+            fin(m, v0); fin(m + NGW, v1); fin(m + 2 * NGW, v2); fin(m + 3 * NGW, v3); if (ex) fin(mx, v4);
         }
     }
 }
@@ -606,10 +771,10 @@
     float* out = a.out(); const float* sk = a.in(2); const float* sv = a.in(3); const float* sp = a.in(4);
 #pragma unroll 4
     for (int i4 = wt; i4 < 128 * 3968; i4 += nwt) { const int b = i4 / 3968, rem = i4 - b * 3968; const size_t o = (size_t)b * 16384 + (size_t)rem * 4;
-        *(f32x4*)(out + O_KS + o) = *(const f32x4*)(sk + o + 512); *(f32x4*)(out + O_VS + o) = *(const f32x4*)(sv + o + 512); }
+        __builtin_nontemporal_store(__builtin_nontemporal_load((const f32x4*)(sk + o + 512)), (f32x4*)(out + O_KS + o)); __builtin_nontemporal_store(__builtin_nontemporal_load((const f32x4*)(sv + o + 512)), (f32x4*)(out + O_VS + o)); }
 #pragma unroll 4
     for (int i4 = wt; i4 < 128 * 1408; i4 += nwt) { const int b = i4 / 1408, rem = i4 - b * 1408; const size_t o = (size_t)b * 7680 + (size_t)rem * 4;
-        *(f32x4*)(out + O_PS + o) = *(const f32x4*)(sp + o + 2048); }
+        __builtin_nontemporal_store(__builtin_nontemporal_load((const f32x4*)(sp + o + 2048)), (f32x4*)(out + O_PS + o)); }
 }
 
 DI int crow(int r, int hi) { return (r & 3) + 8 * (r >> 2) + 4 * hi; }
@@ -622,14 +787,14 @@
     for (int t = 0; t < 5; ++t)
 #pragma unroll
         for (int r = 0; r < 16; ++r) mx = fmaxf(mx, sc[t][r]);
-    mx = fmaxf(mx, __shfl_xor(mx, 32));
+    mx = max32(mx);
     const float m = fmaxf(mx, sink);
     float l = 0.f;
 #pragma unroll
     for (int t = 0; t < 5; ++t)
 #pragma unroll
         for (int r = 0; r < 16; ++r) { const float p = fexp(sc[t][r] - m); sc[t][r] = p; l += p; }
-    l += __shfl_xor(l, 32);
+    l = add32(l);
     l += fexp(sink - m);
     return 1.0f / l;
 }
@@ -862,14 +1027,18 @@
     asm volatile("" : "+v"(lane));
     float* out = a.out(); const int gt = gw * 64 + lane; constexpr int NGT = GRID * 512;
     auto ld4 = [](const bf16_t* p) { const u32x2 w = *(const u32x2*)p; return (f32x4){bflo(w.x), bfhi(w.x), bflo(w.y), bfhi(w.y)}; };
-    for (int i4 = gt; i4 < 128 * 4 * 32; i4 += NGT) { const int c = (i4 & 31) * 4, t = (i4 >> 5) & 3, b = i4 >> 7; const size_t r = (size_t)(MP + b * 4 + t) * 128 + c, o = (size_t)(b * 128 + 124 + t) * 128 + c;
-        *(f32x4*)(out + O_KS + o) = ld4(Kb + r); *(f32x4*)(out + O_VS + o) = ld4(Vb + r); }
-    for (int i4 = gt; i4 < 128 * 4 * 128; i4 += NGT) { const int c = (i4 & 127) * 4, t = (i4 >> 7) & 3, b = i4 >> 9;
-        *(f32x4*)(out + O_PS + (size_t)(b * 15 + 11 + t) * 512 + c) = ld4(UP + (size_t)(MP + b * 4 + t) * 512 + c); }
-    for (int i4 = gt; i4 < 8 * 128 * 32; i4 += NGT) { const int i = i4 * 4, c = i & 127, w = (i >> 7) & 127, b = i >> 14; const size_t r = (size_t)(b * SEQ + 1920 + w) * 128 + c;
-        *(f32x4*)(out + O_KP + i) = ld4(Kb + r); *(f32x4*)(out + O_VP + i) = ld4(Vb + r); }
-    for (int i4 = gt; i4 < 8 * 15 * 128; i4 += NGT) { const int i = i4 * 4, c = i & 511, q = i >> 9, ii = q % 15, b = q / 15;
-        *(f32x4*)(out + O_PP + i) = ld4(UP + (size_t)(b * SEQ + 2033 + ii) * 512 + c); }
+    static_assert(NGT >= 128 * 4 * 128, "one step per copy");
+    const bool p1 = gt < 128 * 4 * 32, p2 = gt < 128 * 4 * 128, p3 = gt < 8 * 128 * 32, p4 = gt < 8 * 15 * 128;
+    const int j1 = p1 ? gt : 0, j2 = p2 ? gt : 0, j3 = p3 ? gt : 0, j4 = p4 ? gt : 0;
+    const int c1 = (j1 & 31) * 4, t1 = (j1 >> 5) & 3, b1 = j1 >> 7; const size_t r1 = (size_t)(MP + b1 * 4 + t1) * 128 + c1, o1 = (size_t)(b1 * 128 + 124 + t1) * 128 + c1;
+    const int c2 = (j2 & 127) * 4, t2 = (j2 >> 7) & 3, b2 = j2 >> 9; const size_t r2 = (size_t)(MP + b2 * 4 + t2) * 512 + c2, o2 = (size_t)(b2 * 15 + 11 + t2) * 512 + c2;
+    const int i3 = j3 * 4, c3 = i3 & 127, w3 = (i3 >> 7) & 127, b3 = i3 >> 14; const size_t r3 = (size_t)(b3 * SEQ + 1920 + w3) * 128 + c3;
+    const int i4 = j4 * 4, c4 = i4 & 511, q4 = i4 >> 9, ii4 = q4 % 15, b4 = q4 / 15; const size_t r4 = (size_t)(b4 * SEQ + 2033 + ii4) * 512 + c4;
+    const f32x4 a1 = ld4(Kb + r1), a2 = ld4(Vb + r1), a3 = ld4(UP + r2), a4 = ld4(Kb + r3), a5 = ld4(Vb + r3), a6 = ld4(UP + r4);
+    if (p1) { __builtin_nontemporal_store(a1, (f32x4*)(out + O_KS + o1)); __builtin_nontemporal_store(a2, (f32x4*)(out + O_VS + o1)); }
+    if (p2) __builtin_nontemporal_store(a3, (f32x4*)(out + O_PS + o2));
+    if (p3) { __builtin_nontemporal_store(a4, (f32x4*)(out + O_KP + i3)); __builtin_nontemporal_store(a5, (f32x4*)(out + O_VP + i3)); }
+    if (p4) __builtin_nontemporal_store(a6, (f32x4*)(out + O_PP + i4));
 }
 
 constexpr int VN_STRIDE = 528, VN_BYTES = 128 * VN_STRIDE;
@@ -938,7 +1107,7 @@
 #pragma unroll
             for (int s = 0; s < 4; ++s) vn[s] = vn[s] * rst[s] * gc;
 #pragma unroll
-            for (int s = 0; s < 4; ++s) osv[(size_t)(b * 4 + s) * DM + c] = vn[s];
+            for (int s = 0; s < 4; ++s) __builtin_nontemporal_store(vn[s], osv + (size_t)(b * 4 + s) * DM + c);
 #pragma unroll
             for (int t = 0; t < 4; ++t) { float mx = bb[t];
 #pragma unroll
@@ -1065,8 +1234,8 @@
 }
 
 constexpr int NPHASE = 15;
-template <class Epi, bool STRIP = false> DI void run_gemm(LAS unsigned char* lds, const int tid, const int bid, int M, const bf16_t* A, const bf16_t* Bt, int N, int K, const float* ssp, const Epi& E) {
-    pg8::Gemm g{A, Bt, M, N, K}; pg8::Order S; S.init(M, N, GRID, bid); S.ssp = ssp; S.rs = (LAS float*)(lds + RS_OFF);
+template <class Epi, bool STRIP = false> DI void run_gemm(LAS unsigned char* lds, const int tid, const int bid, int M, const bf16_t* A, const bf16_t* Bt, int N, int K, const float* ssp, const Epi& E, int pst = MROWS) {
+    pg8::Gemm g{A, Bt, M, N, K}; pg8::Order S; S.init(M, N, GRID, bid); S.ssp = ssp; S.pst = pst; S.rs = (LAS float*)(lds + RS_OFF); S.strip = STRIP;
     pg8::gemm_phase<Epi, pg8::Order, true, true, STRIP>(lds, g, S, E, tid);
 }
 
@@ -1096,7 +1265,7 @@
         if (ph == 0 && (PHM & 1)) prologue(ka, lds, gw, NGW, wave, lane);
         else if ((ph == 1 || ph == 6 || ph == 8 || ph == 13) && (PHM & 2)) {
             const int lh = ph == 1 ? 0 : ph == 6 ? 1 : ph == 8 ? 2 : 3, si = ph == 1 ? 0 : ph == 6 ? 2 : ph == 8 ? 3 : 6;
-            run_gemm(lds, tid, bid, MROWS, XB, (const bf16_t*)(ws + WS_WGU + (size_t)lh * SZ_WGU), NGU, DM, (const float*)(ws + WS_SSP + (size_t)si * SZ_SSP), EpiSwiGLU{ACT});
+            run_gemm(lds, tid, bid, MROWS, XB, (const bf16_t*)(ws + WS_WGU + (size_t)lh * SZ_WGU), NGU, DM, (const float*)(ws + WS_SSP + (size_t)si * SZ_SSP), EpiSwiGLU{ACT}, ph == 1 ? 0 : MROWS);
             if ((ph == 1 || ph == 6) && bid >= 172) convert_set(ka, lds, ph == 1 ? 1 : 3, (bid - 172) * 8 + wave, 84 * 8, wave, lane);
             if (ph == 8 && bid >= 172) state_copies(ka, (bid - 172) * 512 + tid, 84 * 512);
         } else if ((ph == 2 || ph == 7 || ph == 9 || ph == 14 || ph == 5 || ph == 12) && (PHM & 4)) {
@@ -1108,15 +1277,13 @@
             const float* ilo = nullptr; const float* ihi = nullptr;
             float* sspo = (float*)(ws + WS_SSP + (size_t)so * SZ_SSP);
             const bool fin = ph == 14; float* fx = (float*)(ws + WS_SSP + 7 * SZ_SSP); unsigned* fc = (unsigned*)(ws + WS_CTL) + CW_FIN;
-            if (fin) { run_gemm(lds, tid, bid, MP, A, Bt, DM, FF, nullptr, EpiFinal{XB, 0.5f, X, ka.in(7), fx, fc});
-                side_gemm(lds, tid, bid, A, Bt, DM, FF, SideResid{ihi, XB, sspo, 0.5f, X, ka.in(7), fx + (size_t)MP * 4, fc + 64 * 64}); }
+            if (fin) run_gemm<EpiFinal, true>(lds, tid, bid, MP, A, Bt, DM, FF, nullptr, EpiFinal{XB, 0.5f, X, ka.in(7), fx, fc});
             else run_gemm<EpiResid, true>(lds, tid, bid, MP, A, Bt, DM, isd ? FF : DM, nullptr, EpiResid{ilo, ihi, XB, sspo, isd ? 0.5f : 1.0f});
         } else if (ph == 3 && (PHM & 8)) { run_gemm(lds, tid, bid, MROWS, XB, (const bf16_t*)(ws + WS_WIN0), NIN0, DM, (const float*)(ws + WS_SSP + 1 * SZ_SSP), EpiProj0{(bf16_t*)(ws + WS_Q), (bf16_t*)(ws + WS_K), (bf16_t*)(ws + WS_V), (bf16_t*)(ws + WS_UP)});
             if (bid >= 74) convert_set(ka, lds, 2, (bid - 74) * 8 + wave, 182 * 8, wave, lane); }
         else if (ph == 4 && (PHM & 16)) mix0_phase(ka, lds, tid, bid, gw, NGW, wave, lane);
         else if (ph == 10 && (PHM & 32)) { const float* sspi = (const float*)(ws + WS_SSP + 4 * SZ_SSP); float* sspo = (float*)(ws + WS_SSP + 5 * SZ_SSP);
-            run_gemm(lds, tid, bid, MP, XB, (const bf16_t*)(ws + WS_WIN1), NIN1, DM, sspi, EpiGeluUV{(bf16_t*)(ws + WS_U), (bf16_t*)(ws + WS_V1), sspo});
-            side_gemm(lds, tid, bid, XB, (const bf16_t*)(ws + WS_WIN1), NIN1, DM, SideGeluUV{sspi, (bf16_t*)(ws + WS_U), (bf16_t*)(ws + WS_V1), sspo}); }
+            run_gemm<EpiGeluUV, true>(lds, tid, bid, MP, XB, (const bf16_t*)(ws + WS_WIN1), NIN1, DM, sspi, EpiGeluUV{(bf16_t*)(ws + WS_U), (bf16_t*)(ws + WS_V1), sspo}); }
         else if (ph == 11 && (PHM & 64)) sgu_phase(ka, lds, tid, bid, gw, NGW, wave, lane);
         else if (ph == 15 && (PHM & 128)) final_phase(ka, gw, NGW, lane);
 #if defined(REP_PH)
@@ -1139,7 +1306,7 @@
         grid = GRID;
     }
     if (grid < 0) return;
-    (void)hipMemsetAsync((char*)d_ws + WS_CTL + (size_t)CW_BAR * 4, 0, (size_t)(CW_FIN + 80 * 64 - CW_BAR) * 4, stream);
+    (void)hipMemsetAsync((char*)d_ws + WS_CTL + (size_t)CW_BAR * 4, 0, (size_t)(CW_FIN + 96 * 64 - CW_BAR) * 4, stream);
     Args a{};
     for (int i = 0; i < 21; ++i) a.in[i] = (const float*)d_in[i];
     a.out = (float*)d_out; a.ws = (unsigned char*)d_ws;
```

Result: faster. 1.224 ms (-5.4%).
